# Kernel tuning notes

Measured on AMD Instinct MI355X. Metric: run time of the kernel, lower is better.

The kernel has to match this reference:

```python
"""Two-layer hybrid decoder trunk with parallel head groups (Hymba-style).

Each layer is a single mixer sub-layer with DeepNorm post-normalisation and
adaLN conditioning:
    mod = c @ w_ada + b_ada -> (shift, scale, gate)
    u   = x * (1 + scale) + shift
    h   = u @ w_in     (one combined projection, columns split among groups)
    o   = concat[DSA(4 heads), FoX(6 heads), NSA(6 heads)] * silu(g_path)
    x   = LayerNorm(ALPHA * x + (1 + gate) * (o @ w_out))
Inputs:  x (BATCH, SEQ, D_MODEL), c (BATCH, D_MODEL), per-layer weights with a
leading DEPTH axis.  Output: (BATCH, SEQ, D_MODEL).
"""
import jax, jax.numpy as jnp
from jax import lax

D_MODEL = 1024
BATCH = 8
SEQ = 2048
DEPTH = 2

HEAD_DIM = 64
DSA_HEADS = 4
DSA_TOPK = 256
IDX_HEADS = 8
IDX_DIM = 32
FOX_HEADS = 6
NSA_HEADS = 6
NSA_KV_GROUPS = 2
NSA_HPG = NSA_HEADS // NSA_KV_GROUPS
NSA_CMP_LEN = 32
NSA_CMP_STRIDE = 16
NSA_SEL_BLOCK = 64
NSA_SEL_N = 16
NSA_WINDOW = 512
NSA_Q_BLOCK = 64

Q_BLOCK = 128
ROPE_THETA = 10000.0
LN_EPS = 1e-5
ALPHA = (2.0 * DEPTH) ** 0.25
BETA = (8.0 * DEPTH) ** -0.25

DSA_W = DSA_HEADS * HEAD_DIM
FOX_W = FOX_HEADS * HEAD_DIM
NSA_W = NSA_HEADS * HEAD_DIM
NSA_KV_W = NSA_KV_GROUPS * HEAD_DIM
MIX_W = DSA_W + FOX_W + NSA_W

IN_SPLITS = (
    ("dsa_q", DSA_W), ("dsa_k", HEAD_DIM), ("dsa_v", HEAD_DIM),
    ("idx_q", IDX_HEADS * IDX_DIM), ("idx_k", IDX_DIM), ("idx_w", IDX_HEADS),
    ("fox_q", FOX_W), ("fox_k", FOX_W), ("fox_v", FOX_W), ("fox_f", FOX_HEADS),
    ("nsa_q", NSA_W),
    ("nsa_kc", NSA_KV_W), ("nsa_vc", NSA_KV_W),
    ("nsa_ks", NSA_KV_W), ("nsa_vs", NSA_KV_W),
    ("nsa_kw", NSA_KV_W), ("nsa_vw", NSA_KV_W),
    ("nsa_g", 3 * NSA_HEADS),
    ("gate", MIX_W),
)
IN_WIDTH = sum(w for _, w in IN_SPLITS)


def split_cols(h):
    out, off = {}, 0
    for name, w in IN_SPLITS:
        out[name] = h[..., off:off + w]
        off += w
    return out


def layer_norm(x, g, b):
    xf = x.astype(jnp.float32)
    mu = jnp.mean(xf, -1, keepdims=True)
    var = jnp.mean(jnp.square(xf - mu), -1, keepdims=True)
    return ((xf - mu) * lax.rsqrt(var + LN_EPS) * g + b).astype(x.dtype)


def rope(x, pos):
    half = x.shape[-1] // 2
    inv = ROPE_THETA ** (-jnp.arange(half, dtype=jnp.float32) / half)
    ang = pos.astype(jnp.float32)[:, None] * inv[None, :]
    cos = jnp.cos(ang)[:, None, :]
    sin = jnp.sin(ang)[:, None, :]
    x1, x2 = x[..., :half], x[..., half:]
    return jnp.concatenate([x1 * cos - x2 * sin, x1 * sin + x2 * cos], -1).astype(x.dtype)


def masked_softmax(s, mask):
    s = jnp.where(mask, s.astype(jnp.float32), -jnp.inf)
    m = jnp.max(s, -1, keepdims=True)
    m = jnp.where(jnp.isfinite(m), m, 0.0)
    e = jnp.where(mask, jnp.exp(s - m), 0.0)
    return e / jnp.maximum(jnp.sum(e, -1, keepdims=True), 1e-30)


def stack_blocks(out):
    nb, B, T, H, D = out.shape
    return out.transpose(1, 0, 2, 3, 4).reshape(B, nb * T, H, D)


def dsa_mixer(q, k, v, iq, ik, iw):
    B, S, H, D = q.shape
    topk = min(DSA_TOPK, S // 4)
    kpos = jnp.arange(S)
    scale = D ** -0.5
    gather = jax.vmap(lambda kb, ib: kb[ib])

    def block(i):
        t0 = i * Q_BLOCK
        tpos = t0 + jnp.arange(Q_BLOCK)
        qb = lax.dynamic_slice_in_dim(q, t0, Q_BLOCK, 1)
        iqb = lax.dynamic_slice_in_dim(iq, t0, Q_BLOCK, 1)
        iwb = lax.dynamic_slice_in_dim(iw, t0, Q_BLOCK, 1).astype(jnp.float32)
        isc = jnp.einsum("bthd,bsd->bths", iqb, ik).astype(jnp.float32)
        isc = jnp.einsum("bth,bths->bts", iwb, jax.nn.relu(isc))
        causal = kpos[None, :] <= tpos[:, None]
        isc = jnp.where(causal[None], isc, -jnp.inf)
        _, idx = lax.top_k(isc, topk)
        kg = gather(k, idx)
        vg = gather(v, idx)
        valid = idx <= tpos[None, :, None]
        s = jnp.einsum("bthd,btkd->bthk", qb, kg) * scale
        p = masked_softmax(s, valid[:, :, None, :])
        return jnp.einsum("bthk,btkd->bthd", p.astype(v.dtype), vg)

    return stack_blocks(lax.map(block, jnp.arange(S // Q_BLOCK)))


def fox_mixer(q, k, v, logf):
    B, S, H, D = q.shape
    cum = jnp.cumsum(logf.astype(jnp.float32), axis=1).transpose(0, 2, 1)
    kpos = jnp.arange(S)
    scale = D ** -0.5

    def block(i):
        t0 = i * Q_BLOCK
        tpos = t0 + jnp.arange(Q_BLOCK)
        qb = lax.dynamic_slice_in_dim(q, t0, Q_BLOCK, 1)
        cb = lax.dynamic_slice_in_dim(cum, t0, Q_BLOCK, 2)
        s = jnp.einsum("bthd,bshd->bhts", qb, k).astype(jnp.float32) * scale
        s = s + cb[:, :, :, None] - cum[:, :, None, :]
        causal = kpos[None, :] <= tpos[:, None]
        p = masked_softmax(s, causal)
        return jnp.einsum("bhts,bshd->bthd", p.astype(v.dtype), v)

    return stack_blocks(lax.map(block, jnp.arange(S // Q_BLOCK)))


def nsa_compress(kv, pe, w1, w2):
    B, S, G, D = kv.shape
    n_c = (S - NSA_CMP_LEN) // NSA_CMP_STRIDE + 1
    idx = jnp.arange(n_c)[:, None] * NSA_CMP_STRIDE + jnp.arange(NSA_CMP_LEN)[None, :]
    blocks = kv[:, idx] + pe[None, None, :, None, :]
    blocks = blocks.transpose(0, 1, 3, 2, 4).reshape(B, n_c, G, NSA_CMP_LEN * D)
    return jax.nn.silu(blocks @ w1) @ w2


def nsa_mixer(q, q_rot, kc, vc, ks, vs, kw, vw, gates):
    B, S, G, J, D = q.shape
    n_c = kc.shape[1]
    nsb = S // NSA_SEL_BLOCK
    n_sel = min(NSA_SEL_N, nsb)
    scale = D ** -0.5
    cstart = jnp.arange(n_c) * NSA_CMP_STRIDE
    cend = cstart + NSA_CMP_LEN - 1
    bstart = jnp.arange(nsb) * NSA_SEL_BLOCK
    overlap = ((cstart[:, None] < bstart[None, :] + NSA_SEL_BLOCK)
               & (cstart[:, None] + NSA_CMP_LEN > bstart[None, :])).astype(jnp.float32)
    ks_t = ks.transpose(0, 2, 1, 3)
    vs_t = vs.transpose(0, 2, 1, 3)
    pad = ((0, 0), (NSA_WINDOW, 0), (0, 0), (0, 0))
    kw_pad = jnp.pad(kw, pad)
    vw_pad = jnp.pad(vw, pad)
    gather = jax.vmap(jax.vmap(lambda kk, ii: kk[ii]))
    jb = jnp.arange(nsb)
    tok_off = jnp.arange(NSA_SEL_BLOCK)

    def block(i):
        T = NSA_Q_BLOCK
        t0 = i * T
        tpos = t0 + jnp.arange(T)
        qb = lax.dynamic_slice_in_dim(q, t0, T, 1)
        qrb = lax.dynamic_slice_in_dim(q_rot, t0, T, 1)
        gb = lax.dynamic_slice_in_dim(gates, t0, T, 1)
        s = jnp.einsum("btgjd,bcgd->bgjtc", qb, kc) * scale
        p_cmp = masked_softmax(s, cend[None, :] <= tpos[:, None])
        o_cmp = jnp.einsum("bgjtc,bcgd->btgjd", p_cmp.astype(vc.dtype), vc)
        score = jnp.einsum("bgjtc,cn->bgtn", p_cmp, overlap)
        cur = tpos // NSA_SEL_BLOCK
        forced = (jb[None, :] == 0) | (jb[None, :] == cur[:, None]) | (jb[None, :] == cur[:, None] - 1)
        future = bstart[None, :] > tpos[:, None]
        score = jnp.where(forced, jnp.inf, jnp.where(future, -jnp.inf, score))
        _, blk = lax.top_k(score, n_sel)
        tok = (blk[..., None] * NSA_SEL_BLOCK + tok_off).reshape(B, G, T, n_sel * NSA_SEL_BLOCK)
        kg = gather(ks_t, tok)
        vg = gather(vs_t, tok)
        s = jnp.einsum("btgjd,bgtnd->bgjtn", qrb, kg) * scale
        p = masked_softmax(s, (tok <= tpos[None, None, :, None])[:, :, None])
        o_slc = jnp.einsum("bgjtn,bgtnd->btgjd", p.astype(vs.dtype), vg)
        kwb = lax.dynamic_slice_in_dim(kw_pad, t0, NSA_WINDOW + T, 1)
        vwb = lax.dynamic_slice_in_dim(vw_pad, t0, NSA_WINDOW + T, 1)
        kpos = t0 - NSA_WINDOW + jnp.arange(NSA_WINDOW + T)
        wmask = ((kpos[None, :] <= tpos[:, None]) & (kpos[None, :] > tpos[:, None] - NSA_WINDOW)
                 & (kpos[None, :] >= 0))
        s = jnp.einsum("btgjd,bkgd->bgjtk", qrb, kwb) * scale
        p = masked_softmax(s, wmask)
        o_win = jnp.einsum("bgjtk,bkgd->btgjd", p.astype(vw.dtype), vwb)
        o = (gb[:, :, 0, :, :, None] * o_cmp + gb[:, :, 1, :, :, None] * o_slc
             + gb[:, :, 2, :, :, None] * o_win)
        return o.reshape(B, T, G * J, D)

    return stack_blocks(lax.map(block, jnp.arange(S // NSA_Q_BLOCK)))


def hybrid_layer(x, c, w_ada, b_ada, w_in, b_f, cmp_pe, cmp_w1, cmp_w2, w_out, ln_g, ln_b):
    B, S, _ = x.shape
    pos = jnp.arange(S)
    shift, scale, gate = jnp.split(c @ w_ada + b_ada, 3, axis=-1)
    u = x * (1.0 + scale[:, None, :]) + shift[:, None, :]
    h = split_cols(u @ w_in)

    dq = rope(h["dsa_q"].reshape(B, S, DSA_HEADS, HEAD_DIM), pos)
    dk = rope(h["dsa_k"][:, :, None, :], pos)[:, :, 0]
    iq = rope(h["idx_q"].reshape(B, S, IDX_HEADS, IDX_DIM), pos)
    ik = rope(h["idx_k"][:, :, None, :], pos)[:, :, 0]
    iw = h["idx_w"] * (IDX_HEADS ** -0.5)
    o_dsa = dsa_mixer(dq, dk, h["dsa_v"], iq, ik, iw)

    fq = h["fox_q"].reshape(B, S, FOX_HEADS, HEAD_DIM)
    fk = h["fox_k"].reshape(B, S, FOX_HEADS, HEAD_DIM)
    fv = h["fox_v"].reshape(B, S, FOX_HEADS, HEAD_DIM)
    logf = jax.nn.log_sigmoid(h["fox_f"].astype(jnp.float32) + b_f)
    o_fox = fox_mixer(fq, fk, fv, logf)

    kvs = lambda name: h[name].reshape(B, S, NSA_KV_GROUPS, HEAD_DIM)
    nq = h["nsa_q"].reshape(B, S, NSA_HEADS, HEAD_DIM)
    nq_rot = rope(nq, pos)
    kc = nsa_compress(kvs("nsa_kc"), cmp_pe[0], cmp_w1[0], cmp_w2[0])
    vc = nsa_compress(kvs("nsa_vc"), cmp_pe[1], cmp_w1[1], cmp_w2[1])
    ks = rope(kvs("nsa_ks"), pos)
    kw = rope(kvs("nsa_kw"), pos)
    gates = jax.nn.sigmoid(h["nsa_g"].reshape(B, S, 3, NSA_KV_GROUPS, NSA_HPG))
    grp = lambda t: t.reshape(B, S, NSA_KV_GROUPS, NSA_HPG, HEAD_DIM)
    o_nsa = nsa_mixer(grp(nq), grp(nq_rot), kc, vc, ks, kvs("nsa_vs"), kw, kvs("nsa_vw"), gates)

    mix = jnp.concatenate([o_dsa.reshape(B, S, DSA_W), o_fox.reshape(B, S, FOX_W),
                           o_nsa.reshape(B, S, NSA_W)], axis=-1)
    y = (mix * jax.nn.silu(h["gate"])) @ w_out
    return layer_norm(ALPHA * x + (1.0 + gate[:, None, :]) * y, ln_g, ln_b)


def setup_inputs(seed: int = 0) -> dict:
    key = jax.random.key(seed)
    ks = jax.random.split(key, 12)
    D = D_MODEL
    L = NSA_CMP_LEN
    nrm = lambda k, shape, s: jax.random.normal(k, shape, jnp.float32) * s
    return {
        "x": nrm(ks[0], (BATCH, SEQ, D), 1.0),
        "c": nrm(ks[1], (BATCH, D), 1.0),
        "w_ada": nrm(ks[2], (DEPTH, D, 3 * D), 0.1 * D ** -0.5),
        "b_ada": nrm(ks[3], (DEPTH, 3 * D), 0.01),
        "w_in": nrm(ks[4], (DEPTH, D, IN_WIDTH), D ** -0.5),
        "b_f": jax.random.uniform(ks[5], (DEPTH, FOX_HEADS), jnp.float32, 1.0, 4.0),
        "cmp_pe": nrm(ks[6], (DEPTH, 2, L, HEAD_DIM), 0.1),
        "cmp_w1": nrm(ks[7], (DEPTH, 2, L * HEAD_DIM, HEAD_DIM), (L * HEAD_DIM) ** -0.5),
        "cmp_w2": nrm(ks[8], (DEPTH, 2, HEAD_DIM, HEAD_DIM), HEAD_DIM ** -0.5),
        "w_out": nrm(ks[9], (DEPTH, MIX_W, D), BETA * MIX_W ** -0.5),
        "ln_g": 1.0 + nrm(ks[10], (DEPTH, D), 0.01),
        "ln_b": nrm(ks[11], (DEPTH, D), 0.01),
    }


def reference(x, c, w_ada, b_ada, w_in, b_f, cmp_pe, cmp_w1, cmp_w2, w_out, ln_g, ln_b):
    for l in range(DEPTH):
        x = hybrid_layer(x, c, w_ada[l], b_ada[l], w_in[l], b_f[l], cmp_pe[l], cmp_w1[l],
                         cmp_w2[l], w_out[l], ln_g[l], ln_b[l])
    return x
```

## Files before the change

kernel.hip:

```cpp
#include <hip/hip_runtime.h>
#include <hip/hip_cooperative_groups.h>
#include <stdint.h>
#include <stdio.h>
namespace cg = cooperative_groups;

#define DEV __device__ __forceinline__
typedef unsigned short bf16_t;
typedef short bf16x8 __attribute__((ext_vector_type(8)));
typedef short s16x4 __attribute__((ext_vector_type(4)));
typedef float f32x16 __attribute__((ext_vector_type(16)));
typedef float f32x4 __attribute__((ext_vector_type(4)));
typedef float f32x2 __attribute__((ext_vector_type(2)));
typedef unsigned u32x4 __attribute__((ext_vector_type(4)));
typedef unsigned u32x2 __attribute__((ext_vector_type(2)));
typedef short v4i16_t __attribute__((ext_vector_type(4)));
#define LDSAS __attribute__((address_space(3)))

constexpr int NB = 8, S = 2048, DM = 1024, NTOK = NB * S;
constexpr int HP = 4160, UP = 1088, WP = 1088, ZP = 1056, W1P = 2112;
constexpr int C_DSAQ = 0, C_DSAK = 256, C_DSAV = 320, C_IDXQ = 384, C_IDXK = 640, C_MISC = 672, C_FOXQ = 704, C_FOXK = 1088, C_FOXV = 1472,
              C_NSAQ = 1856, C_KC = 2240, C_VC = 2368, C_KS = 2496, C_VS = 2624, C_KW = 2752, C_VW = 2880, C_GATE = 3008;
constexpr float LOG2E = 1.4426950408889634f;
constexpr float QS = 0.125f * LOG2E;
constexpr float ALPHA = 1.4142135623730951f;
constexpr float NEG_INF = -__builtin_huge_valf();

constexpr size_t WS_CTRL = 0;
constexpr size_t WS_MOD = 16384;
constexpr size_t WS_CS64 = WS_MOD + 2 * 8 * 3072 * 4;
constexpr size_t WS_CS32 = WS_CS64 + 2048 * 32 * 8;
constexpr size_t WS_WINT = WS_CS32 + 2048 * 16 * 8;
constexpr size_t WS_WOUTT = WS_WINT + (size_t)2 * 4096 * WP * 2;
constexpr size_t WS_W1T = WS_WOUTT + (size_t)2 * 1024 * WP * 2;
constexpr size_t WS_U = WS_W1T + (size_t)2 * 2 * 64 * W1P * 2;
constexpr size_t WS_MIX = WS_U + (size_t)NTOK * UP * 2;
constexpr size_t WS_QROT = WS_MIX + (size_t)NTOK * UP * 2;
constexpr size_t WS_IW = WS_QROT + (size_t)NTOK * 384 * 2;
constexpr size_t WS_GSIG = WS_IW + (size_t)NTOK * 8 * 4;
constexpr size_t WS_LOGF = WS_GSIG + (size_t)NTOK * 20 * 4;
constexpr size_t WS_KC = WS_LOGF + (size_t)8 * 6 * 2048 * 4;
constexpr size_t WS_VC = WS_KC + (size_t)8 * 2 * 128 * 64 * 2;
constexpr size_t WS_H = WS_VC + (size_t)8 * 2 * 128 * 64 * 2;
constexpr size_t WS_END = WS_H + (size_t)NTOK * HP * 2;
static_assert(WS_END <= (size_t)256 * 1024 * 1024, "workspace");

constexpr int SMEM_BYTES = 78848;

struct Params {
    const float *x, *c, *w_ada, *b_ada, *w_in, *b_f, *cmp_pe, *cmp_w1, *cmp_w2, *w_out, *ln_g, *ln_b;
    float* out; char* ws;
};

#define OPAQUE_V(x) asm volatile("" : "+v"(x))
#define CR(r) (((r) & 3) + 8 * ((r) >> 2))
DEV int crow(int r, int h) { return (r & 3) + 8 * (r >> 2) + 4 * h; }
typedef __bf16 bf16x2_t __attribute__((ext_vector_type(2)));
DEV unsigned cvt_pk(float lo, float hi) { const f32x2 v = {lo, hi}; return __builtin_bit_cast(unsigned, __builtin_convertvector(v, bf16x2_t)); }
DEV float bf_lo(unsigned v) { return __uint_as_float(v << 16); }
DEV float bf_hi(unsigned v) { return __uint_as_float(v & 0xffff0000u); }
DEV f32x16 mfma(bf16x8 a, bf16x8 b, f32x16 c) { return __builtin_amdgcn_mfma_f32_32x32x16_bf16(a, b, c, 0, 0, 0); }
DEV float fexp2(float x) { return __builtin_amdgcn_exp2f(x); }
DEV s16x4 vtr(const char* p) { return __builtin_bit_cast(s16x4, __builtin_amdgcn_ds_read_tr16_b64_v4i16((LDSAS v4i16_t*)p)); }
DEV bf16x8 cat4(s16x4 a, s16x4 b) { bf16x8 r; r[0] = a[0]; r[1] = a[1]; r[2] = a[2]; r[3] = a[3]; r[4] = b[0]; r[5] = b[1]; r[6] = b[2]; r[7] = b[3]; return r; }
DEV u32x4 pack8(const float* v) { u32x4 r; r.x = cvt_pk(v[0], v[1]); r.y = cvt_pk(v[2], v[3]); r.z = cvt_pk(v[4], v[5]); r.w = cvt_pk(v[6], v[7]); return r; }
DEV float sigmoidf_(float v) { return 1.0f / (1.0f + __expf(-v)); }

DEV void sincos_acc(float a, float& sn, float& cs) {
    const float q = rintf(a * 0.6366197723675814f);
    float y = fmaf(-q, 1.5703125f, a); y = fmaf(-q, 4.837512969970703125e-4f, y); y = fmaf(-q, 7.54978995489188216e-8f, y);
    const float z = y * y;
    const float sp = y + y * z * (-1.6666654611e-1f + z * (8.3321608736e-3f + z * (-1.9515295891e-4f)));
    const float cp = 1.0f + z * (-0.5f + z * (4.166664568298827e-2f + z * (-1.388731625493765e-3f + z * 2.443315711809948e-5f)));
    const int qi = ((int)q) & 3;
    sn = (qi == 0) ? sp : (qi == 1) ? cp : (qi == 2) ? -sp : -cp;
    cs = (qi == 0) ? cp : (qi == 1) ? -sp : (qi == 2) ? -cp : sp;
}

DEV int win_srccol(int n) {
    if (n < 672) return n;
    if (n < 704) { const int j = n - 672; return j < 8 ? 672 + j : (j < 14 ? 1832 + (j - 8) : 2990 + (j - 14)); }
    if (n < 1856) return 680 + (n - 704);
    if (n < 3008) return 1838 + (n - 1856);
    if (n < 4032) return n;
    return -1;
}
DEV void transpose_unit(const float* __restrict__ src, int ldsrc, bf16_t* __restrict__ dst, int ldd, int n0, int k0, bool winmap, char* smem) {
    float* t = (float*)smem;
    int tid_ = threadIdx.x; OPAQUE_V(tid_); const int tid = tid_;
    {
        const int nn = tid & 63, n = n0 + nn; const int sc = winmap ? win_srccol(n) : n;
#pragma unroll
        for (int i = 0; i < 16; ++i) { const int kk = (tid >> 6) + 4 * i; t[kk * 65 + nn] = sc >= 0 ? src[(size_t)(k0 + kk) * ldsrc + sc] : 0.f; }
    }
    __syncthreads();
    {
        const int nn = tid >> 2, kq = tid & 3; float v[16];
#pragma unroll
        for (int j = 0; j < 16; ++j) v[j] = t[(kq * 16 + j) * 65 + nn];
        u32x4* d = (u32x4*)(dst + (size_t)(n0 + nn) * ldd + k0 + kq * 16);
        d[0] = pack8(v); d[1] = pack8(v + 8);
    }
    __syncthreads();
}
DEV void mod_unit(const Params& p, int L, int cgi, char* smem) {
    float* cs = (float*)smem;
    float* red = (float*)(smem + 32768);
    int tid_ = threadIdx.x; OPAQUE_V(tid_); const int tid = tid_;
#pragma unroll
    for (int i = 0; i < 32; ++i) cs[tid + 256 * i] = p.c[tid + 256 * i];
    __syncthreads();
    const int cc = tid & 31, kk = tid >> 5, col = cgi * 32 + cc;
    float acc[8];
#pragma unroll
    for (int b = 0; b < 8; ++b) acc[b] = 0.f;
    const float* w = p.w_ada + ((size_t)L * 1024 + kk * 128) * 3072 + col;
#pragma unroll 8
    for (int k = 0; k < 128; ++k) {
        const float wv = w[(size_t)k * 3072];
#pragma unroll
        for (int b = 0; b < 8; ++b) acc[b] = fmaf(cs[b * 1024 + kk * 128 + k], wv, acc[b]);
    }
#pragma unroll
    for (int b = 0; b < 8; ++b) red[(kk * 8 + b) * 32 + cc] = acc[b];
    __syncthreads();
    {
        const int b = tid >> 5; float s = p.b_ada[L * 3072 + col];
#pragma unroll
        for (int k2 = 0; k2 < 8; ++k2) s += red[(k2 * 8 + b) * 32 + cc];
        ((float*)(p.ws + WS_MOD))[(L * 8 + b) * 3072 + col] = s;
    }
    __syncthreads();
}
DEV void phase_prep(const Params& p, char* smem) {
    constexpr int N_MOD = 192, N_TAB = 384, N_WIN = 2048, N_WOUT = 512, N_W1 = 128;
    constexpr int TOT = N_MOD + N_TAB + N_WIN + N_WOUT + N_W1;
    for (int u = blockIdx.x; u < TOT; u += gridDim.x) {
        int v = u;
        if (v < N_MOD) { mod_unit(p, v / 96, v % 96, smem); continue; }
        v -= N_MOD;
        if (v < N_TAB) {
            int tx_ = threadIdx.x; OPAQUE_V(tx_); const int idx = v * 256 + tx_;
            if (idx < 65536) {
                const int pos = idx >> 5, i = idx & 31; const float inv = powf(10000.0f, -(float)i / 32.0f);
                float sn, cs; sincos_acc((float)pos * inv, sn, cs);
                ((f32x2*)(p.ws + WS_CS64))[idx] = (f32x2){cs, sn};
            } else {
                const int id2 = idx - 65536; const int pos = id2 >> 4, i = id2 & 15; const float inv = powf(10000.0f, -(float)i / 16.0f);
                float sn, cs; sincos_acc((float)pos * inv, sn, cs);
                ((f32x2*)(p.ws + WS_CS32))[id2] = (f32x2){cs, sn};
            }
            continue;
        }
        v -= N_TAB;
        if (v < N_WIN) { const int L = v >> 10, r = v & 1023, nt = r >> 4, kt = r & 15;
            transpose_unit(p.w_in + (size_t)L * 1024 * 4032, 4032, (bf16_t*)(p.ws + WS_WINT) + (size_t)L * 4096 * WP, WP, nt * 64, kt * 64, true, smem); continue; }
        v -= N_WIN;
        if (v < N_WOUT) { const int L = v >> 8, r = v & 255, nt = r >> 4, kt = r & 15;
            transpose_unit(p.w_out + (size_t)L * 1024 * 1024, 1024, (bf16_t*)(p.ws + WS_WOUTT) + (size_t)L * 1024 * WP, WP, nt * 64, kt * 64, false, smem); continue; }
        v -= N_WOUT;
        { const int lk = v >> 5, kt = v & 31;
            transpose_unit(p.cmp_w1 + (size_t)lk * 2048 * 64, 64, (bf16_t*)(p.ws + WS_W1T) + (size_t)lk * 64 * W1P, W1P, 0, kt * 64, false, smem); }
    }
}

DEV void phase_u1(const Params& p) {
    const float* mod = (const float*)(p.ws + WS_MOD);
    bf16_t* U = (bf16_t*)(p.ws + WS_U);
    for (int u = blockIdx.x; u < 2048; u += gridDim.x) {
        int tx_ = threadIdx.x; OPAQUE_V(tx_);
#pragma unroll
        for (int i = 0; i < 4; ++i) {
            const int e = tx_ + 256 * i, row = 8 * u + (e >> 7), c8 = (e & 127) * 8, b = row >> 11;
            const f32x4* xp = (const f32x4*)(p.x + (size_t)row * 1024 + c8);
            const f32x4* sh = (const f32x4*)(mod + (size_t)b * 3072 + c8);
            const f32x4* sc = (const f32x4*)(mod + (size_t)b * 3072 + 1024 + c8);
            float v[8];
#pragma unroll
            for (int q = 0; q < 2; ++q) { const f32x4 xv = xp[q], s1 = sc[q], s0 = sh[q];
#pragma unroll
                for (int k = 0; k < 4; ++k) v[4 * q + k] = fmaf(xv[k], 1.0f + s1[k], s0[k]); }
            *(u32x4*)(U + (size_t)row * UP + c8) = pack8(v);
        }
    }
}

constexpr int KP = 72, CTP = 132;
DEV void gemm_kloop(const bf16_t* __restrict__ X, int ldx, const bf16_t* __restrict__ W, int ldw, int K, int m0, int n0, char* smem, f32x16 (&acc)[2][2], int tid) {
    const int lane = tid & 63, w = __builtin_amdgcn_readfirstlane(tid >> 6), wm = w >> 1, wn = w & 1, r32 = lane & 31, h = lane >> 5;
    const bf16_t* xg[2]; const bf16_t* wg[2];
#pragma unroll
    for (int i = 0; i < 2; ++i) { const int row = 16 * (2 * w + i) + (lane >> 2), kc = (lane & 3) ^ ((row >> 2) & 3);
        xg[i] = X + (size_t)(m0 + row) * ldx + kc * 8; wg[i] = W + (size_t)(n0 + row) * ldw + kc * 8; }
#define GEMM_STAGE(kt) do { const int st_ = ((kt) & 3) * 16384; _Pragma("unroll") for (int i = 0; i < 2; ++i) { \
        __builtin_amdgcn_global_load_lds((const unsigned*)(xg[i] + (kt) * 32), (LDSAS unsigned*)(smem + st_ + (2 * w + i) * 1024), 16, 0, 0); \
        __builtin_amdgcn_global_load_lds((const unsigned*)(wg[i] + (kt) * 32), (LDSAS unsigned*)(smem + st_ + 8192 + (2 * w + i) * 1024), 16, 0, 0); } } while (0)
#pragma unroll
    for (int i = 0; i < 2; ++i)
#pragma unroll
        for (int j = 0; j < 2; ++j)
#pragma unroll
            for (int r = 0; r < 16; ++r) acc[i][j][r] = 0.f;
    const int nk = K / 32;
    int offA[2], offB[2];
#pragma unroll
    for (int i = 0; i < 2; ++i) { const int ra = wm * 64 + 32 * i + r32, rb = wn * 64 + 32 * i + r32;
        offA[i] = 8192 + ra * 64 + ((h ^ ((ra >> 2) & 3)) << 4); offB[i] = rb * 64 + ((h ^ ((rb >> 2) & 3)) << 4); }
    GEMM_STAGE(0); GEMM_STAGE(1); GEMM_STAGE(2);
    for (int kt = 0; kt < nk; ++kt) {
        if (kt + 2 < nk) asm volatile("s_waitcnt vmcnt(8)" ::: "memory");
        else if (kt + 1 < nk) asm volatile("s_waitcnt vmcnt(4)" ::: "memory");
        else asm volatile("s_waitcnt vmcnt(0)" ::: "memory");
        __builtin_amdgcn_s_barrier();
        asm volatile("" ::: "memory");
        if (kt + 3 < nk) GEMM_STAGE(kt + 3);
        const char* st = smem + (kt & 3) * 16384;
#pragma unroll
        for (int s2 = 0; s2 < 2; ++s2) {
            bf16x8 a[2], b[2];
#pragma unroll
            for (int i = 0; i < 2; ++i) { a[i] = *(const bf16x8*)(st + (offA[i] ^ (s2 << 5))); b[i] = *(const bf16x8*)(st + (offB[i] ^ (s2 << 5))); }
#pragma unroll
            for (int i = 0; i < 2; ++i)
#pragma unroll
                for (int j = 0; j < 2; ++j) acc[i][j] = mfma(a[i], b[j], acc[i][j]);
        }
    }
#undef GEMM_STAGE
    __syncthreads();
}
DEV void acc_to_ct(const f32x16 (&acc)[2][2], char* smem, int tid) {
    const int lane = tid & 63, w = __builtin_amdgcn_readfirstlane(tid >> 6), wm = w >> 1, wn = w & 1, r32 = lane & 31, h = lane >> 5;
    float* Ct = (float*)smem;
#pragma unroll
    for (int i = 0; i < 2; ++i)
#pragma unroll
        for (int j = 0; j < 2; ++j)
#pragma unroll
            for (int a = 0; a < 4; ++a) {
                f32x4 v = {acc[i][j][4 * a], acc[i][j][4 * a + 1], acc[i][j][4 * a + 2], acc[i][j][4 * a + 3]};
                *(f32x4*)(Ct + (wn * 64 + 32 * j + r32) * CTP + wm * 64 + 32 * i + 8 * a + 4 * h) = v;
            }
    __syncthreads();
}

constexpr int CSP = 136;
DEV float silu_fast(float a) { return a * __builtin_amdgcn_rcpf(1.0f + fexp2(-LOG2E * a)); }
DEV void cs_store4(bf16_t* Cs, int row, int col, float a, float b, float c, float d) { u32x2 v; v.x = cvt_pk(a, b); v.y = cvt_pk(c, d); *(u32x2*)(Cs + row * CSP + col) = v; }
DEV void phase_gemm_in(const Params& p, int L, char* smem) {
    const bf16_t* U = (const bf16_t*)(p.ws + WS_U);
    const bf16_t* W = (const bf16_t*)(p.ws + WS_WINT) + (size_t)L * 4096 * WP;
    bf16_t* H = (bf16_t*)(p.ws + WS_H);
    bf16_t* Cs = (bf16_t*)smem;
    for (int u = blockIdx.x; u < 4096; u += gridDim.x) {
        int tid_ = threadIdx.x; OPAQUE_V(tid_); const int tid = tid_;
        const int lane = tid & 63, w = __builtin_amdgcn_readfirstlane(tid >> 6), wm = w >> 1, wn = w & 1, r32 = lane & 31, h = lane >> 5;
        const int mt = u >> 5, nt = u & 31, m0 = mt * 128, c64 = 2 * nt + wm;
        f32x16 acc[2][2];
        gemm_kloop(U, UP, W, WP, 1024, m0, nt * 128, smem, acc, tid);
        const bool is_rope64 = c64 <= 4 || (c64 >= 29 && c64 <= 34) || c64 == 39 || c64 == 40 || c64 == 43 || c64 == 44;
        const bool is_nsaq = c64 >= 29 && c64 <= 34;
        f32x16 rot0[2], rot1[2];
#pragma unroll
        for (int j = 0; j < 2; ++j) {
            const int trow = 64 * wn + 32 * j + r32, token = m0 + trow, pos = token & 2047;
            f32x16& A0 = acc[0][j]; f32x16& A1 = acc[1][j];
            if (is_rope64) {
                const float sc = (c64 <= 3 || is_nsaq) ? QS : 1.0f;
                const f32x2* ct = (const f32x2*)(p.ws + WS_CS64) + pos * 32 + 4 * h;
#pragma unroll
                for (int a = 0; a < 4; ++a) {
                    const f32x4 c01 = *(const f32x4*)(ct + 8 * a), c23 = *(const f32x4*)(ct + 8 * a + 2);
                    const float cs_[4] = {c01[0], c01[2], c23[0], c23[2]}, sn_[4] = {c01[1], c01[3], c23[1], c23[3]};
#pragma unroll
                    for (int k = 0; k < 4; ++k) { const float x1 = A0[4 * a + k], x2 = A1[4 * a + k];
                        const float o1 = (x1 * cs_[k] - x2 * sn_[k]) * sc, o2 = (x1 * sn_[k] + x2 * cs_[k]) * sc;
                        if (is_nsaq) { rot0[j][4 * a + k] = o1; rot1[j][4 * a + k] = o2; A0[4 * a + k] = x1 * sc; A1[4 * a + k] = x2 * sc; }
                        else { A0[4 * a + k] = o1; A1[4 * a + k] = o2; } }
                }
            } else if ((c64 >= 6 && c64 <= 10)) {
                const f32x2* ct = (const f32x2*)(p.ws + WS_CS32) + pos * 16 + 4 * h;
#pragma unroll
                for (int a = 0; a < 2; ++a) {
                    const f32x4 c01 = *(const f32x4*)(ct + 8 * a), c23 = *(const f32x4*)(ct + 8 * a + 2);
                    const float cs_[4] = {c01[0], c01[2], c23[0], c23[2]}, sn_[4] = {c01[1], c01[3], c23[1], c23[3]};
#pragma unroll
                    for (int k = 0; k < 4; ++k) {
                        { const float x1 = A0[4 * a + k], x2 = A0[4 * (a + 2) + k]; A0[4 * a + k] = x1 * cs_[k] - x2 * sn_[k]; A0[4 * (a + 2) + k] = x1 * sn_[k] + x2 * cs_[k]; }
                        if (c64 != 10) { const float x1 = A1[4 * a + k], x2 = A1[4 * (a + 2) + k]; A1[4 * a + k] = x1 * cs_[k] - x2 * sn_[k]; A1[4 * (a + 2) + k] = x1 * sn_[k] + x2 * cs_[k]; }
                    }
                }
                if (c64 == 10) {
                    const int b = token >> 11;
                    float* iw = (float*)(p.ws + WS_IW) + (size_t)token * 8 + 4 * h;
                    *(f32x4*)iw = (f32x4){A1[0], A1[1], A1[2], A1[3]} * 0.35355339059327373f;
                    float* lf = (float*)(p.ws + WS_LOGF) + (size_t)b * 6 * 2048 + pos; float* gs = (float*)(p.ws + WS_GSIG) + (size_t)token * 20;
#pragma unroll
                    for (int a = 1; a < 4; ++a)
#pragma unroll
                        for (int k = 0; k < 4; ++k) {
                            const int f = 8 * a + k;
                            const float v = A1[4 * a + k];
                            if (a == 1) {
                                if (h == 0 || k < 2) { const int e = 4 * h + k; const float x = v + p.b_f[L * 6 + e]; lf[(size_t)e * 2048] = fminf(x, 0.f) - log1pf(expf(-fabsf(x))); }
                                else gs[k - 2] = 1.0f / (1.0f + expf(-v));
                            } else gs[f + 4 * h - 14] = 1.0f / (1.0f + expf(-v));
                        }
                }
            } else {
                const bool isq = (c64 >= 11 && c64 <= 16), silu = c64 >= 47;
#pragma unroll
                for (int r = 0; r < 16; ++r) {
                    if (silu) { A0[r] = silu_fast(A0[r]); A1[r] = silu_fast(A1[r]); }
                    else if (isq) { A0[r] *= QS; A1[r] *= QS; }
                }
            }
#pragma unroll
            for (int a = 0; a < 4; ++a) {
                cs_store4(Cs, trow, 64 * wm + 8 * a + 4 * h, A0[4 * a], A0[4 * a + 1], A0[4 * a + 2], A0[4 * a + 3]);
                cs_store4(Cs, trow, 64 * wm + 32 + 8 * a + 4 * h, A1[4 * a], A1[4 * a + 1], A1[4 * a + 2], A1[4 * a + 3]);
            }
        }
        __syncthreads();
#pragma unroll
        for (int it = 0; it < 8; ++it) { const int row = (tid >> 4) + 16 * it, ch = tid & 15;
            *(u32x4*)(H + (size_t)(m0 + row) * HP + nt * 128 + ch * 8) = *(const u32x4*)(Cs + row * CSP + ch * 8); }
        if (nt >= 14 && nt <= 17) {
            __syncthreads();
            if (is_nsaq) {
#pragma unroll
                for (int j = 0; j < 2; ++j) { const int trow = 64 * wn + 32 * j + r32;
#pragma unroll
                    for (int a = 0; a < 4; ++a) {
                        cs_store4(Cs, trow, 64 * wm + 8 * a + 4 * h, rot0[j][4 * a], rot0[j][4 * a + 1], rot0[j][4 * a + 2], rot0[j][4 * a + 3]);
                        cs_store4(Cs, trow, 64 * wm + 32 + 8 * a + 4 * h, rot1[j][4 * a], rot1[j][4 * a + 1], rot1[j][4 * a + 2], rot1[j][4 * a + 3]);
                    } }
            }
            __syncthreads();
            bf16_t* QR = (bf16_t*)(p.ws + WS_QROT);
#pragma unroll
            for (int it = 0; it < 8; ++it) { const int row = (tid >> 4) + 16 * it, ch = tid & 15; const int cc = 2 * nt + (ch >> 3);
                if (cc >= 29 && cc <= 34) *(u32x4*)(QR + (size_t)(m0 + row) * 384 + (cc - 29) * 64 + (ch & 7) * 8) = *(const u32x4*)(Cs + row * CSP + ch * 8); }
        }
        __syncthreads();
    }
}
DEV void phase_out(const Params& p, int L, char* smem) {
    const bf16_t* A = (const bf16_t*)(p.ws + WS_MIX);
    const bf16_t* W = (const bf16_t*)(p.ws + WS_WOUTT) + (size_t)L * 1024 * WP;
    float* Z = (float*)(p.ws + WS_H);
    const float* mod = (const float*)(p.ws + WS_MOD) + (size_t)L * 8 * 3072;
    for (int u = blockIdx.x; u < 1024; u += gridDim.x) {
        const int mt = u >> 3, nt = u & 7, m0 = mt * 128, n0 = nt * 128;
        int tx_ = threadIdx.x; OPAQUE_V(tx_);
        { f32x16 acc[2][2]; gemm_kloop(A, UP, W, WP, 1024, m0, n0, smem, acc, tx_); acc_to_ct(acc, smem, tx_); }
        const float* Ct = (const float*)smem;
#pragma unroll
        for (int i = 0; i < 16; ++i) {
            const int item = tx_ + 256 * i, row = item >> 5, c4 = (item & 31) * 4, token = m0 + row, b = token >> 11;
            const f32x4 y = *(const f32x4*)(Ct + row * CTP + c4);
            const f32x4 g = *(const f32x4*)(mod + (size_t)b * 3072 + 2048 + n0 + c4);
            f32x4 z;
#pragma unroll
            for (int k = 0; k < 4; ++k) z[k] = (1.0f + g[k]) * y[k];
            *(f32x4*)(Z + (size_t)token * ZP + n0 + c4) = z;
        }
        __syncthreads();
    }
}
DEV void phase_ln(const Params& p, int L) {
    const float* Z = (const float*)(p.ws + WS_H);
    const float* xin = L == 0 ? p.x : p.out;
    const float* mod = (const float*)(p.ws + WS_MOD) + (size_t)8 * 3072;
    bf16_t* U = (bf16_t*)(p.ws + WS_U);
    for (int u = blockIdx.x; u < 1024; u += gridDim.x) {
        int tx_ = threadIdx.x; OPAQUE_V(tx_);
        const int lane = tx_ & 63, w = __builtin_amdgcn_readfirstlane(tx_ >> 6);
        for (int rr = 0; rr < 4; ++rr) {
            const int row = u * 16 + w * 4 + rr, b = row >> 11;
            f32x4 v[4]; float s = 0.f;
#pragma unroll
            for (int i = 0; i < 4; ++i) { const f32x4 xv = *(const f32x4*)(xin + (size_t)row * 1024 + 256 * i + 4 * lane);
                v[i] = *(const f32x4*)(Z + (size_t)row * ZP + 256 * i + 4 * lane) + ALPHA * xv; s += (v[i][0] + v[i][1]) + (v[i][2] + v[i][3]); }
#pragma unroll
            for (int o = 32; o >= 1; o >>= 1) s += __shfl_xor(s, o);
            const float mean = s * (1.0f / 1024.0f); float q = 0.f;
#pragma unroll
            for (int i = 0; i < 4; ++i)
#pragma unroll
                for (int k = 0; k < 4; ++k) { const float d = v[i][k] - mean; q = fmaf(d, d, q); }
#pragma unroll
            for (int o = 32; o >= 1; o >>= 1) q += __shfl_xor(q, o);
            const float rstd = rsqrtf(q * (1.0f / 1024.0f) + 1e-5f);
#pragma unroll
            for (int i = 0; i < 4; ++i) {
                const int col = 256 * i + 4 * lane;
                const f32x4 g = *(const f32x4*)(p.ln_g + L * 1024 + col), bb = *(const f32x4*)(p.ln_b + L * 1024 + col);
                f32x4 o;
#pragma unroll
                for (int k = 0; k < 4; ++k) o[k] = (v[i][k] - mean) * rstd * g[k] + bb[k];
                *(f32x4*)(p.out + (size_t)row * 1024 + col) = o;
                if (L == 0) {
                    const f32x4 sh = *(const f32x4*)(mod + (size_t)b * 3072 + col), sc = *(const f32x4*)(mod + (size_t)b * 3072 + 1024 + col);
                    u32x2 pk; pk.x = cvt_pk(fmaf(o[0], 1.0f + sc[0], sh[0]), fmaf(o[1], 1.0f + sc[1], sh[1])); pk.y = cvt_pk(fmaf(o[2], 1.0f + sc[2], sh[2]), fmaf(o[3], 1.0f + sc[3], sh[3]));
                    *(u32x2*)(U + (size_t)row * UP + col) = pk;
                }
            }
        }
    }
}

constexpr int KT_BYTES = 64 * KP * 2, VT_BYTES = 8192;
struct KVRegs { u32x4 k[2], v[2]; };
DEV void kv_load(KVRegs& r, const bf16_t* __restrict__ kg, const bf16_t* __restrict__ vg, size_t pitch, int tid) {
#pragma unroll
    for (int i = 0; i < 2; ++i) { const int c = tid + 256 * i, row = c >> 3, ch = c & 7;
        r.k[i] = *(const u32x4*)(kg + (size_t)row * pitch + ch * 8); r.v[i] = *(const u32x4*)(vg + (size_t)row * pitch + ch * 8); }
}
DEV void kv_store(const KVRegs& r, char* ksm, char* vsm, int tid) {
#pragma unroll
    for (int i = 0; i < 2; ++i) { const int c = tid + 256 * i, row = c >> 3, ch = c & 7;
        *(u32x4*)(ksm + (row * KP + ch * 8) * 2) = r.k[i];
        *(u32x4*)(vsm + (ch >> 2) * 4096 + row * 64 + (ch & 3) * 16) = r.v[i]; }
}
DEV void load_qf(const bf16_t* q  , int h, bf16x8* qf) {
#pragma unroll
    for (int s = 0; s < 4; ++s) qf[s] = *(const bf16x8*)(q + 16 * s + 8 * h);
}
DEV void qk_tile(const char* ksm, const bf16x8* qf, int r32, int h, f32x16& s0, f32x16& s1) {
#pragma unroll
    for (int r = 0; r < 16; ++r) { s0[r] = 0.f; s1[r] = 0.f; }
#pragma unroll
    for (int s = 0; s < 4; ++s) {
        const bf16x8 a0 = *(const bf16x8*)(ksm + (r32 * KP + 16 * s + 8 * h) * 2);
        const bf16x8 a1 = *(const bf16x8*)(ksm + ((32 + r32) * KP + 16 * s + 8 * h) * 2);
        s0 = mfma(a0, qf[s], s0); s1 = mfma(a1, qf[s], s1);
    }
}
DEV void pv_tile(const char* vsm, int kofs, const f32x16& pt, int lane, f32x16& o0, f32x16& o1) {
    const int h = lane >> 5;
    const char* vb = vsm + ((lane >> 4) & 1) * 32 + (lane & 3) * 8 + (4 * h + ((lane & 15) >> 2) + kofs) * 64;
#pragma unroll
    for (int sp = 0; sp < 2; ++sp) {
        bf16x8 pb;
        { u32x4 t; t.x = cvt_pk(pt[8 * sp], pt[8 * sp + 1]); t.y = cvt_pk(pt[8 * sp + 2], pt[8 * sp + 3]); t.z = cvt_pk(pt[8 * sp + 4], pt[8 * sp + 5]); t.w = cvt_pk(pt[8 * sp + 6], pt[8 * sp + 7]); pb = __builtin_bit_cast(bf16x8, t); }
        const bf16x8 a0 = cat4(vtr(vb + (16 * sp) * 64), vtr(vb + (16 * sp + 8) * 64));
        const bf16x8 a1 = cat4(vtr(vb + 4096 + (16 * sp) * 64), vtr(vb + 4096 + (16 * sp + 8) * 64));
        o0 = mfma(a0, pb, o0); o1 = mfma(a1, pb, o1);
    }
}
DEV void flash_update(f32x16& s0, f32x16& s1, float& m, float& l, f32x16& o0, f32x16& o1, const char* vsm, int lane) {
    float mx = NEG_INF;
#pragma unroll
    for (int r = 0; r < 16; ++r) mx = fmaxf(mx, fmaxf(s0[r], s1[r]));
    mx = fmaxf(mx, __shfl_xor(mx, 32));
    const float mn = fmaxf(m, mx), mu = (mn == NEG_INF) ? 0.f : mn;
    const float alpha = fexp2(m - mu);
    m = mn;
    float ps = 0.f;
#pragma unroll
    for (int r = 0; r < 16; ++r) { s0[r] = fexp2(s0[r] - mu); s1[r] = fexp2(s1[r] - mu); ps += s0[r] + s1[r]; }
    l = fmaf(l, alpha, ps);
#pragma unroll
    for (int r = 0; r < 16; ++r) { o0[r] *= alpha; o1[r] *= alpha; }
    pv_tile(vsm, 0, s0, lane, o0, o1);
    pv_tile(vsm, 32, s1, lane, o0, o1);
}
DEV f32x16 qk32(const char* kbase, const bf16x8* qf, int r32, int h) {
    f32x16 s;
#pragma unroll
    for (int r = 0; r < 16; ++r) s[r] = 0.f;
#pragma unroll
    for (int k = 0; k < 4; ++k) { const bf16x8 a = *(const bf16x8*)(kbase + (r32 * KP + 16 * k + 8 * h) * 2); s = mfma(a, qf[k], s); }
    return s;
}
DEV void flash_update32(f32x16& s, float& m, float& l, f32x16& o0, f32x16& o1, const char* vsm, int kofs, int hstride, int lane) {
    float mx = NEG_INF;
#pragma unroll
    for (int r = 0; r < 16; ++r) mx = fmaxf(mx, s[r]);
    mx = fmaxf(mx, __shfl_xor(mx, 32));
    const float mn = fmaxf(m, mx), mu = (mn == NEG_INF) ? 0.f : mn;
    const float alpha = fexp2(m - mu);
    m = mn;
    float ps = 0.f;
#pragma unroll
    for (int r = 0; r < 16; ++r) { s[r] = fexp2(s[r] - mu); ps += s[r]; }
    l = fmaf(l, alpha, ps);
#pragma unroll
    for (int r = 0; r < 16; ++r) { o0[r] *= alpha; o1[r] *= alpha; }
    const int h = lane >> 5;
    const char* vb = vsm + ((lane >> 4) & 1) * 32 + (lane & 3) * 8 + (4 * h + ((lane & 15) >> 2) + kofs) * 64;
#pragma unroll
    for (int sp = 0; sp < 2; ++sp) {
        u32x4 t; t.x = cvt_pk(s[8 * sp], s[8 * sp + 1]); t.y = cvt_pk(s[8 * sp + 2], s[8 * sp + 3]); t.z = cvt_pk(s[8 * sp + 4], s[8 * sp + 5]); t.w = cvt_pk(s[8 * sp + 6], s[8 * sp + 7]);
        const bf16x8 pb = __builtin_bit_cast(bf16x8, t);
        const bf16x8 a0 = cat4(vtr(vb + (16 * sp) * 64), vtr(vb + (16 * sp + 8) * 64));
        const bf16x8 a1 = cat4(vtr(vb + hstride + (16 * sp) * 64), vtr(vb + hstride + (16 * sp + 8) * 64));
        o0 = mfma(a0, pb, o0); o1 = mfma(a1, pb, o1);
    }
}
DEV void qk_tile_c(const char* ksm, const bf16x8* qf, int r32, int h, const f32x16& c0, const f32x16& c1, f32x16& s0, f32x16& s1) {
    s0 = c0; s1 = c1;
#pragma unroll
    for (int s = 0; s < 4; ++s) {
        const bf16x8 a0 = *(const bf16x8*)(ksm + (r32 * KP + 16 * s + 8 * h) * 2);
        const bf16x8 a1 = *(const bf16x8*)(ksm + ((32 + r32) * KP + 16 * s + 8 * h) * 2);
        s0 = mfma(a0, qf[s], s0); s1 = mfma(a1, qf[s], s1);
    }
}
DEV float max3f(float a, float b, float c) { return fmaxf(fmaxf(a, b), c); }
struct FlashSt { float mref, l; bool unset; f32x16 o0, o1; };
DEV void flash_init(FlashSt& st) { st.mref = 0.f; st.l = 0.f; st.unset = true;
#pragma unroll
    for (int r = 0; r < 16; ++r) { st.o0[r] = 0.f; st.o1[r] = 0.f; } }
DEV bool flash_lazy(f32x16& s0, f32x16& s1, FlashSt& st, const char* vsm, int lane) {
    float mx = max3f(s0[0], s0[1], s1[0]);
#pragma unroll
    for (int r = 1; r < 16; r += 1) mx = (r & 1) ? max3f(mx, s0[r], s1[r]) : mx;
#pragma unroll
    for (int r = 2; r < 16; r += 2) mx = max3f(mx, s0[r], s1[r]);
    mx = fmaxf(mx, __shfl_xor(mx, 32));
    const bool fin = mx > NEG_INF;
    const bool need = fin && (st.unset || mx > 8.0f);
    bool moved = false;
    if (__any(need)) {
        const bool upd = fin && (st.unset || mx > 0.f);
        const float delta = upd ? mx : 0.f;
        const float alpha = st.unset ? 1.0f : fexp2(-delta);
        st.mref += delta; st.l *= alpha;
#pragma unroll
        for (int r = 0; r < 16; ++r) { st.o0[r] *= alpha; st.o1[r] *= alpha; s0[r] -= delta; s1[r] -= delta; }
        st.unset = st.unset && !fin;
        moved = true;
    }
    float ps = 0.f;
#pragma unroll
    for (int r = 0; r < 16; ++r) { s0[r] = fexp2(s0[r]); s1[r] = fexp2(s1[r]); ps += s0[r] + s1[r]; }
    st.l += ps;
    pv_tile(vsm, 0, s0, lane, st.o0, st.o1);
    pv_tile(vsm, 32, s1, lane, st.o0, st.o1);
    return moved;
}
DEV void fill16(f32x16& t, float v) {
#pragma unroll
    for (int r = 0; r < 16; ++r) t[r] = v; }
DEV void write_mix(const Params& p, size_t token, int mixcol0, const f32x16& o0, const f32x16& o1, int h) {
    const bf16_t* G = (const bf16_t*)(p.ws + WS_H) + token * HP + C_GATE + mixcol0;
    bf16_t* M = (bf16_t*)(p.ws + WS_MIX) + token * UP + mixcol0;
#pragma unroll
    for (int dt = 0; dt < 2; ++dt)
#pragma unroll
        for (int a = 0; a < 4; ++a) {
            const int d = 32 * dt + 8 * a + 4 * h;
            const u32x2 g = *(const u32x2*)(G + d);
            const f32x16& o = dt ? o1 : o0;
            u32x2 r; r.x = cvt_pk(o[4 * a] * bf_lo(g.x), o[4 * a + 1] * bf_hi(g.x)); r.y = cvt_pk(o[4 * a + 2] * bf_lo(g.y), o[4 * a + 3] * bf_hi(g.y));
            *(u32x2*)(M + d) = r;
        }
}

DEV void fox_unit(const Params& p, int b, int hh, int qb, char* smem) {
    char* ksm = smem; char* vsm = smem + KT_BYTES; float* cum = (float*)(smem + KT_BYTES + VT_BYTES);
    float* wtot = cum + 2048;
    int tid_ = threadIdx.x; OPAQUE_V(tid_); const int tid = tid_, lane = tid & 63, w = __builtin_amdgcn_readfirstlane(tid >> 6), r32 = lane & 31, h = lane >> 5;
    const int q0 = qb * 128, nneed = q0 + 128;
    const bf16_t* H = (const bf16_t*)(p.ws + WS_H) + (size_t)b * S * HP;
    {
        const float* lf = (const float*)(p.ws + WS_LOGF) + ((size_t)b * 6 + hh) * 2048;
        float v[8]; float s = 0.f;
        if (tid * 8 < nneed) { const f32x4 a = *(const f32x4*)(lf + tid * 8), c = *(const f32x4*)(lf + tid * 8 + 4);
            v[0] = a[0]; v[1] = a[1]; v[2] = a[2]; v[3] = a[3]; v[4] = c[0]; v[5] = c[1]; v[6] = c[2]; v[7] = c[3]; }
        else {
#pragma unroll
            for (int e = 0; e < 8; ++e) v[e] = 0.f; }
#pragma unroll
        for (int e = 0; e < 8; ++e) { s += v[e]; v[e] = s; }
        float inc = s;
#pragma unroll
        for (int o = 1; o < 64; o <<= 1) { const float t = __shfl_up(inc, o); if (lane >= o) inc += t; }
        if (lane == 63) wtot[w] = inc;
        __syncthreads();
        float base = inc - s;
        for (int k = 0; k < w; ++k) base += wtot[k];
        if (tid * 8 < nneed) {
#pragma unroll
            for (int e = 0; e < 8; ++e) cum[tid * 8 + e] = (base + v[e]) * LOG2E; }
        __syncthreads();
    }
    const int tq = q0 + 32 * w + r32;
    bf16x8 qf[4]; load_qf(H + (size_t)tq * HP + C_FOXQ + 64 * hh, h, qf);
    const float cb = cum[tq];
    FlashSt st; flash_init(st);
    const int ntiles = nneed / 64, mylast = (q0 + 32 * w + 31) >> 6, wt0 = q0 + 32 * w;
    KVRegs kvr; kv_load(kvr, H + (size_t)(ntiles - 1) * 64 * HP + C_FOXK + 64 * hh, H + (size_t)(ntiles - 1) * 64 * HP + C_FOXV + 64 * hh, HP, tid);
    for (int kt = ntiles - 1; kt >= 0; --kt) {
        __syncthreads();
        kv_store(kvr, ksm, vsm, tid);
        __syncthreads();
        if (kt > 0) kv_load(kvr, H + (size_t)(kt - 1) * 64 * HP + C_FOXK + 64 * hh, H + (size_t)(kt - 1) * 64 * HP + C_FOXV + 64 * hh, HP, tid);
        if (kt <= mylast) {
            const float cbm = cb - st.mref;
            f32x16 c0, c1;
#pragma unroll
            for (int a = 0; a < 4; ++a) {
                const f32x4 k0 = *(const f32x4*)(cum + kt * 64 + 8 * a + 4 * h), k1 = *(const f32x4*)(cum + kt * 64 + 32 + 8 * a + 4 * h);
#pragma unroll
                for (int k = 0; k < 4; ++k) { c0[4 * a + k] = cbm - k0[k]; c1[4 * a + k] = cbm - k1[k]; }
            }
            if (kt * 64 + 63 > wt0) {
                int lim = tq - 64 * kt - 4 * h; OPAQUE_V(lim);
#pragma unroll
                for (int r = 0; r < 16; ++r) { c0[r] = CR(r) <= lim ? c0[r] : NEG_INF; c1[r] = (CR(r) + 32) <= lim ? c1[r] : NEG_INF; }
            }
            f32x16 s0, s1; qk_tile_c(ksm, qf, r32, h, c0, c1, s0, s1);
            flash_lazy(s0, s1, st, vsm, lane);
        }
    }
    float l = st.l; l += __shfl_xor(l, 32);
    const float inv = 1.0f / l;
    f32x16 o0, o1;
#pragma unroll
    for (int r = 0; r < 16; ++r) { o0[r] = st.o0[r] * inv; o1[r] = st.o1[r] * inv; }
    write_mix(p, (size_t)b * S + tq, 256 + 64 * hh, o0, o1, h);
    __syncthreads();
}

constexpr int BMP = 65;
#ifndef DSA_REP_TOPK
#define DSA_REP_TOPK 1
#endif
#ifndef DSA_REP_IDX
#define DSA_REP_IDX 1
#endif
DEV unsigned ford(float f) { const unsigned u = __float_as_uint(f); return u ^ ((u >> 31) ? 0xffffffffu : 0x80000000u); }
constexpr int TK_NB = 256;
DEV unsigned funord(unsigned k) { return k ^ ((k >> 31) ? 0x80000000u : 0xffffffffu); }
DEV void topk_row(const float* sc, int n, unsigned* bmrow, unsigned* hist  , int lane) {
    const int nch = (n + 63) >> 6;
    if (n <= 256) {
        if (lane < 32) { const int lo = 64 * lane; unsigned long long msk = 0ull;
            if (lo < n) { const int c = n - lo; msk = c >= 64 ? ~0ull : ((1ull << c) - 1ull); }
            bmrow[2 * lane] = (unsigned)msk; bmrow[2 * lane + 1] = (unsigned)(msk >> 32); }
        return;
    }
    const float PINF = __builtin_huge_valf();
    float v[32]; float vmax = NEG_INF, vmin = PINF;
#pragma unroll
    for (int i = 0; i < 32; ++i) {
        v[i] = NEG_INF;
        if (i < nch) { v[i] = sc[64 * i + lane]; vmax = fmaxf(vmax, v[i]);
            if (i < nch - 1) vmin = fminf(vmin, v[i]); else vmin = fminf(vmin, v[i] == NEG_INF ? PINF : v[i]); }
    }
#pragma unroll
    for (int o = 32; o >= 1; o >>= 1) { vmax = fmaxf(vmax, __shfl_xor(vmax, o)); vmin = fminf(vmin, __shfl_xor(vmin, o)); }
    float Tf; bool tiecut = false; int need_eq = 0;
    if (!(vmax > vmin)) { Tf = vmax; tiecut = true; }
    else {
        const float scale = (float)(TK_NB - 1) / (vmax - vmin);
        int bn[32];
#pragma unroll
        for (int q = 0; q < TK_NB / 64; ++q) hist[64 * q + lane] = 0u;
        __builtin_amdgcn_wave_barrier();
#pragma unroll
        for (int i = 0; i < 32; ++i) { bn[i] = TK_NB - 1;
            if (i < nch) { int b = (int)((vmax - v[i]) * scale); b = b > TK_NB - 1 ? TK_NB - 1 : b; bn[i] = b; atomicAdd(&hist[b], 1u); } }
        __builtin_amdgcn_wave_barrier();
        unsigned hb[4]; unsigned sl = 0u;
#pragma unroll
        for (int q = 0; q < 4; ++q) { hb[q] = hist[4 * lane + q]; sl += hb[q]; }
        unsigned pre = sl;
#pragma unroll
        for (int o = 1; o < 64; o <<= 1) { const unsigned t = __shfl_up(pre, o); if (lane >= o) pre += t; }
        const unsigned long long ge = __ballot(pre >= 256u);
        const int Ls = __ffsll((long long)ge) - 1;
        int bstar = 4 * lane; unsigned abv = pre - sl;
        { unsigned cum = pre - sl; bool found = false;
#pragma unroll
          for (int q = 0; q < 4; ++q) { if (!found && cum + hb[q] >= 256u) { bstar = 4 * lane + q; abv = cum; found = true; } cum += hb[q]; } }
        bstar = __shfl(bstar, Ls); abv = __shfl(abv, Ls);
        const int need = 256 - (int)abv;
        const unsigned cntb = hist[bstar];
        __builtin_amdgcn_wave_barrier();
        unsigned T;
        if (cntb > (unsigned)TK_NB) {
            T = 0u;
            for (int bit = 31; bit >= 0; --bit) {
                const unsigned cand = T | (1u << bit); int cnt = 0;
#pragma unroll
                for (int i = 0; i < 32; ++i) if (i < nch) cnt += __popcll(__ballot(ford(v[i]) >= cand));
                if (cnt >= 256) T = cand;
            }
            tiecut = true;
        } else {
            int base = 0;
            const unsigned long long lt = (1ull << lane) - 1ull;
#pragma unroll
            for (int i = 0; i < 32; ++i) if (i < nch) {
                const bool isb = bn[i] == bstar;
                const unsigned long long bal = __ballot(isb);
                if (bal) { if (isb) hist[base + __popcll(bal & lt)] = ford(v[i]); base += __popcll(bal); }
            }
            __builtin_amdgcn_wave_barrier();
            unsigned c[TK_NB / 64];
#pragma unroll
            for (int q = 0; q < TK_NB / 64; ++q) c[q] = (64 * q + lane < (int)cntb) ? hist[64 * q + lane] : 0u;
            const int ncq = ((int)cntb + 63) >> 6;
            T = 0u;
            for (int bit = 31; bit >= 0; --bit) {
                const unsigned cand = T | (1u << bit); int cnt = 0;
#pragma unroll
                for (int q = 0; q < TK_NB / 64; ++q) if (q < ncq) cnt += __popcll(__ballot(c[q] >= cand));
                if (cnt >= need) T = cand;
            }
            int cgt = 0, ceq = 0;
#pragma unroll
            for (int q = 0; q < TK_NB / 64; ++q) if (q < ncq) { cgt += __popcll(__ballot(c[q] > T)); ceq += __popcll(__ballot(c[q] == T)); }
            need_eq = need - cgt;
            tiecut = ceq != need_eq;
            __builtin_amdgcn_wave_barrier();
        }
        Tf = __uint_as_float(funord(T));
    }
    if (!tiecut) {
#pragma unroll
        for (int i = 0; i < 32; ++i) { unsigned long long sm = 0ull; if (i < nch) sm = __ballot(v[i] >= Tf);
            bmrow[2 * i] = (unsigned)sm; bmrow[2 * i + 1] = (unsigned)(sm >> 32); }
    } else {
        int ngt = 0;
#pragma unroll
        for (int i = 0; i < 32; ++i) if (i < nch) ngt += __popcll(__ballot(v[i] > Tf));
        const int need = 256 - ngt; int running = 0;
        const unsigned long long lt = (1ull << lane) - 1ull;
#pragma unroll
        for (int i = 0; i < 32; ++i) {
            unsigned long long sm = 0ull;
            if (i < nch) {
                const bool eq = v[i] == Tf; const unsigned long long bal = __ballot(eq);
                const int pre = running + __popcll(bal & lt);
                const bool sel = (v[i] > Tf) || (eq && pre < need);
                running += __popcll(bal);
                sm = __ballot(sel);
            }
            bmrow[2 * i] = (unsigned)sm; bmrow[2 * i + 1] = (unsigned)(sm >> 32);
        }
    }
}
DEV void dsa_unit(const Params& p, int b, int qb, char* smem) {
    float* sc = (float*)smem;
    unsigned* bm = (unsigned*)(smem + 65536);
    unsigned* hist = (unsigned*)(smem + 65536 + 32 * BMP * 4) + __builtin_amdgcn_readfirstlane(threadIdx.x >> 6) * TK_NB;
    char* ksm = smem; char* vsm = smem + KT_BYTES;
    int tid_ = threadIdx.x; OPAQUE_V(tid_); const int tid = tid_, lane = tid & 63, w = __builtin_amdgcn_readfirstlane(tid >> 6), r32 = lane & 31, h = lane >> 5;
    const int t0 = qb * 32;
    const bf16_t* H = (const bf16_t*)(p.ws + WS_H) + (size_t)b * S * HP;
    const float* IW = (const float*)(p.ws + WS_IW) + (size_t)b * S * 8;
    for (int sb = 0; sb < 4; ++sb) {
        const int ts = t0 + 8 * sb, nkeys = ts + 8, nkt = ((nkeys + 63) >> 6) << 1;
        const int tl = 2 * ((r32 >> 2) & 1) + (r32 >> 4), head = ((r32 >> 3) & 1) * 4 + (r32 & 3);
        bf16x8 af[2][2]; f32x4 wv[2][4];
#pragma unroll
        for (int mt = 0; mt < 2; ++mt) {
#pragma unroll
            for (int ks = 0; ks < 2; ++ks) af[mt][ks] = *(const bf16x8*)(H + (size_t)(ts + 4 * mt + tl) * HP + C_IDXQ + 32 * head + 16 * ks + 8 * h);
#pragma unroll
            for (int a = 0; a < 4; ++a) wv[mt][a] = *(const f32x4*)(IW + (size_t)(ts + 4 * mt + 2 * h + (a >> 1)) * 8 + (a & 1) * 4);
        }
#pragma unroll 1
        for (int rep_ = 0; rep_ < DSA_REP_IDX; ++rep_) {
        bf16x8 bfn[2];
        if (w < nkt) {
#pragma unroll
            for (int ks = 0; ks < 2; ++ks) bfn[ks] = *(const bf16x8*)(H + (size_t)(32 * w + r32) * HP + C_IDXK + 16 * ks + 8 * h); }
        for (int kt = w; kt < nkt; kt += 4) {
            const int key = 32 * kt + r32;
            bf16x8 bf[2]; bf[0] = bfn[0]; bf[1] = bfn[1];
            if (kt + 4 < nkt) {
#pragma unroll
                for (int ks = 0; ks < 2; ++ks) bfn[ks] = *(const bf16x8*)(H + (size_t)(key + 128) * HP + C_IDXK + 16 * ks + 8 * h); }
#pragma unroll
            for (int mt = 0; mt < 2; ++mt) {
                f32x16 acc;
#pragma unroll
                for (int r = 0; r < 16; ++r) acc[r] = 0.f;
                acc = mfma(af[mt][0], bf[0], acc); acc = mfma(af[mt][1], bf[1], acc);
                float sA = 0.f, sB = 0.f;
#pragma unroll
                for (int a = 0; a < 2; ++a)
#pragma unroll
                    for (int k = 0; k < 4; ++k) { sA = fmaf(wv[mt][a][k], fmaxf(acc[4 * a + k], 0.f), sA); sB = fmaf(wv[mt][a + 2][k], fmaxf(acc[4 * (a + 2) + k], 0.f), sB); }
                const int rowA = 4 * mt + 2 * h, tokA = ts + rowA;
                sc[rowA * 2048 + key] = key <= tokA ? sA + 0.0f : NEG_INF;
                sc[(rowA + 1) * 2048 + key] = key <= tokA + 1 ? sB + 0.0f : NEG_INF;
            }
        }
        }
        __syncthreads();
#pragma unroll 1
        for (int rr = 0; rr < 2 * DSA_REP_TOPK; ++rr) { const int row = 2 * w + (rr & 1); topk_row(sc + row * 2048, ts + row + 1, bm + (8 * sb + row) * BMP, hist, lane); }
        __syncthreads();
    }
    const int tq = t0 + r32;
    bf16x8 qf[4]; load_qf(H + (size_t)tq * HP + C_DSAQ + 64 * w, h, qf);
    FlashSt st; flash_init(st);
    f32x16 negm; fill16(negm, 0.f);
    const int ntiles = ((t0 + 31) >> 6) + 1;
    KVRegs kvr; kv_load(kvr, H + C_DSAK, H + C_DSAV, HP, tid);
    for (int kt = 0; kt < ntiles; ++kt) {
        __syncthreads();
        kv_store(kvr, ksm, vsm, tid);
        __syncthreads();
        if (kt + 1 < ntiles) kv_load(kvr, H + (size_t)(kt + 1) * 64 * HP + C_DSAK, H + (size_t)(kt + 1) * 64 * HP + C_DSAV, HP, tid);
        f32x16 s0, s1; qk_tile_c(ksm, qf, r32, h, negm, negm, s0, s1);
        const unsigned w0 = bm[r32 * BMP + 2 * kt] >> (4 * h), w1 = bm[r32 * BMP + 2 * kt + 1] >> (4 * h);
#pragma unroll
        for (int r = 0; r < 16; ++r) { const int bit = (r & 3) + 8 * (r >> 2);
            s0[r] = ((w0 >> bit) & 1u) ? s0[r] : NEG_INF; s1[r] = ((w1 >> bit) & 1u) ? s1[r] : NEG_INF; }
        if (flash_lazy(s0, s1, st, vsm, lane)) fill16(negm, -st.mref);
    }
    float l = st.l; l += __shfl_xor(l, 32);
    const float inv = l > 0.f ? 1.0f / l : 0.f;
    f32x16 o0, o1;
#pragma unroll
    for (int r = 0; r < 16; ++r) { o0[r] = st.o0[r] * inv; o1[r] = st.o1[r] * inv; }
    write_mix(p, (size_t)b * S + tq, 64 * w, o0, o1, h);
    __syncthreads();
}

DEV void cmp_unit(const Params& p, int L, int kv, int b, int g, int cc, char* smem) {
    float* red = (float*)smem;
    float* hid = (float*)(smem + 32768);
    int tid_ = threadIdx.x; OPAQUE_V(tid_); const int tid = tid_, lane = tid & 63, w = __builtin_amdgcn_readfirstlane(tid >> 6), r32 = lane & 31, h = lane >> 5;
    const bf16_t* H = (const bf16_t*)(p.ws + WS_H) + (size_t)b * S * HP + (kv ? C_VC : C_KC) + 64 * g;
    const bf16_t* W1 = (const bf16_t*)(p.ws + WS_W1T) + (size_t)(L * 2 + kv) * 64 * W1P;
    const float* pe = p.cmp_pe + (size_t)(L * 2 + kv) * 32 * 64;
    int c = cc * 32 + r32; if (c > 126) c = 126;
    f32x16 acc[2];
#pragma unroll
    for (int r = 0; r < 16; ++r) { acc[0][r] = 0.f; acc[1][r] = 0.f; }
#pragma unroll 4
    for (int ks = w * 32; ks < w * 32 + 32; ++ks) {
        const int li = ks >> 2, d0 = (ks & 3) * 16 + 8 * h;
        const u32x4 raw = *(const u32x4*)(H + (size_t)(16 * c + li) * HP + d0);
        const f32x4 p0 = *(const f32x4*)(pe + li * 64 + d0), p1 = *(const f32x4*)(pe + li * 64 + d0 + 4);
        u32x4 t; t.x = cvt_pk(bf_lo(raw.x) + p0[0], bf_hi(raw.x) + p0[1]); t.y = cvt_pk(bf_lo(raw.y) + p0[2], bf_hi(raw.y) + p0[3]);
        t.z = cvt_pk(bf_lo(raw.z) + p1[0], bf_hi(raw.z) + p1[1]); t.w = cvt_pk(bf_lo(raw.w) + p1[2], bf_hi(raw.w) + p1[3]);
        const bf16x8 a = __builtin_bit_cast(bf16x8, t);
#pragma unroll
        for (int nt = 0; nt < 2; ++nt) { const bf16x8 bw = *(const bf16x8*)(W1 + (size_t)(32 * nt + r32) * W1P + 16 * ks + 8 * h); acc[nt] = mfma(a, bw, acc[nt]); }
    }
#pragma unroll
    for (int nt = 0; nt < 2; ++nt)
#pragma unroll
        for (int r = 0; r < 16; ++r) red[(w * 32 + crow(r, h)) * 64 + 32 * nt + r32] = acc[nt][r];
    __syncthreads();
#pragma unroll
    for (int i = 0; i < 8; ++i) { const int e = tid + 256 * i; const float v = red[e] + red[2048 + e] + red[4096 + e] + red[6144 + e]; hid[e] = v / (1.0f + __expf(-v)); }
    __syncthreads();
    {
        const int cl = tid >> 3, n2 = (tid & 7) * 8; const float* w2 = p.cmp_w2 + (size_t)(L * 2 + kv) * 64 * 64;
        float o[8];
#pragma unroll
        for (int e = 0; e < 8; ++e) o[e] = 0.f;
        for (int n = 0; n < 64; ++n) { const float hv = hid[cl * 64 + n]; const f32x4 wa = *(const f32x4*)(w2 + n * 64 + n2), wb = *(const f32x4*)(w2 + n * 64 + n2 + 4);
#pragma unroll
            for (int e = 0; e < 4; ++e) { o[e] = fmaf(hv, wa[e], o[e]); o[4 + e] = fmaf(hv, wb[e], o[4 + e]); } }
        const int cg_ = cc * 32 + cl;
        if (cg_ >= 127) {
#pragma unroll
            for (int e = 0; e < 8; ++e) o[e] = 0.f; }
        bf16_t* dst = (bf16_t*)(p.ws + (kv ? WS_VC : WS_KC)) + ((size_t)(b * 2 + g) * 128 + cg_) * 64 + n2;
        *(u32x4*)dst = pack8(o);
    }
    __syncthreads();
}

constexpr int KC_BYTES = 128 * KP * 2;
DEV void nsa_unit(const Params& p, int b, int g, int qb, int j, char* smem) {
    char* kcs = smem;
    char* vcs = smem + KC_BYTES;
    char* ksm = smem + KC_BYTES + 16384;
    char* vsm = ksm + KT_BYTES;
    float* scr = (float*)(vsm + VT_BYTES);
    unsigned* uni = (unsigned*)(scr + 4 * 32 * 33);
    int tid_ = threadIdx.x; OPAQUE_V(tid_); const int tid = tid_, lane = tid & 63, w = __builtin_amdgcn_readfirstlane(tid >> 6), r32 = lane & 31, h = lane >> 5;
    const int q0 = qb * 128, tq = q0 + 32 * w + r32;
    const bf16_t* H = (const bf16_t*)(p.ws + WS_H) + (size_t)b * S * HP;
    {
        const bf16_t* kc = (const bf16_t*)(p.ws + WS_KC) + (size_t)(b * 2 + g) * 128 * 64;
        const bf16_t* vc = (const bf16_t*)(p.ws + WS_VC) + (size_t)(b * 2 + g) * 128 * 64;
#pragma unroll
        for (int i = 0; i < 4; ++i) { const int c = tid + 256 * i, row = c >> 3, ch = c & 7;
            *(u32x4*)(kcs + (row * KP + ch * 8) * 2) = *(const u32x4*)(kc + row * 64 + ch * 8);
            *(u32x4*)(vcs + (ch >> 2) * 8192 + row * 64 + (ch & 3) * 16) = *(const u32x4*)(vc + row * 64 + ch * 8); }
    }
    __syncthreads();
    const int clim_ = tq >= 31 ? ((tq - 31) >> 4) : -1;
    const int climh = (clim_ > 126 ? 126 : clim_) - 4 * h;
    float B4[16], E[16];
#pragma unroll
    for (int i = 0; i < 16; ++i) { B4[i] = 0.f; E[i] = 0.f; }
#pragma unroll 1
    for (int jj = 0; jj < 3; ++jj) {
        bf16x8 qf[4]; load_qf(H + (size_t)tq * HP + C_NSAQ + 64 * (3 * g + jj), h, qf);
        float mrun = NEG_INF, lrun = 0.f;
#pragma unroll
        for (int n = 0; n < 4; ++n) {
            f32x16 st = qk32(kcs + n * 32 * KP * 2, qf, r32, h);
            float mx = NEG_INF;
            int lim = climh; OPAQUE_V(lim);
#pragma unroll
            for (int r = 0; r < 16; ++r) { st[r] = (32 * n + CR(r)) <= lim ? st[r] : NEG_INF; mx = fmaxf(mx, st[r]); }
            const float mn = fmaxf(mrun, mx), mu = mn == NEG_INF ? 0.f : mn;
            float ps = 0.f;
#pragma unroll
            for (int r = 0; r < 16; ++r) ps += fexp2(st[r] - mu);
            lrun = fmaf(lrun, fexp2(mrun - mu), ps); mrun = mn;
            __builtin_amdgcn_sched_barrier(0);
        }
        const float mo = __shfl_xor(mrun, 32), lo = __shfl_xor(lrun, 32);
        const float M = fmaxf(mrun, mo), Mu = M == NEG_INF ? 0.f : M;
        const float Lt = lrun * fexp2(mrun - Mu) + lo * fexp2(mo - Mu);
        const float inv = 1.0f / fmaxf(Lt, 1e-30f);
#pragma unroll
        for (int n = 0; n < 4; ++n) {
            f32x16 st = qk32(kcs + n * 32 * KP * 2, qf, r32, h);
            int lim = climh; OPAQUE_V(lim);
#pragma unroll
            for (int a = 0; a < 4; ++a) {
                float pr[4];
#pragma unroll
                for (int k = 0; k < 4; ++k) pr[k] = (32 * n + 8 * a + k) <= lim ? fexp2(st[4 * a + k] - Mu) * inv : 0.f;
                B4[4 * n + a] += (pr[0] + pr[1]) + (pr[2] + pr[3]); E[4 * n + a] += pr[3];
            }
            __builtin_amdgcn_sched_barrier(0);
        }
    }
    {
        float* my = scr + (w * 32 + r32) * 33;
#pragma unroll
        for (int i = 0; i < 16; ++i) { const float eo = __shfl_xor(E[i], 32); E[i] = eo; }
#pragma unroll
        for (int i = 0; i < 16; ++i) { const float prev = h ? E[i] : (i > 0 ? E[i - 1] : 0.f); my[2 * i + h] = B4[i] + prev; }
    }
    __builtin_amdgcn_wave_barrier();
    unsigned sel;
    {
        const float* my = scr + (w * 32 + r32) * 33; const int cur = tq >> 6;
        float v[32];
#pragma unroll
        for (int n = 0; n < 32; ++n) { float s_ = my[n]; const bool forced = (n == 0) || (n == cur) || (n == cur - 1); const bool fut = 64 * n > tq;
            v[n] = forced ? __builtin_huge_valf() : (fut ? NEG_INF : s_); }
        unsigned mk = 0u;
#pragma unroll
        for (int i = 0; i < 32; ++i) {
            int rank = 0;
#pragma unroll
            for (int n = 0; n < 32; ++n) { if (n < i) rank += (v[n] >= v[i]) ? 1 : 0; else if (n > i) rank += (v[n] > v[i]) ? 1 : 0; }
            if (rank < 16 && 64 * i <= tq) mk |= 1u << i;
        }
        sel = mk;
    }
    unsigned wsel = sel;
#pragma unroll
    for (int o = 16; o >= 1; o >>= 1) wsel |= __shfl_xor(wsel, o);
    if (lane == 0) uni[w] = wsel;
    __syncthreads();
    const unsigned bsel = uni[0] | uni[1] | uni[2] | uni[3];
    const float* gs = (const float*)(p.ws + WS_GSIG) + ((size_t)b * S + tq) * 20;
    const float g0 = gs[0 * 6 + g * 3 + j], g1 = gs[1 * 6 + g * 3 + j], g2 = gs[2 * 6 + g * 3 + j];
    f32x16 ot0, ot1;
    {
        bf16x8 qf[4]; load_qf(H + (size_t)tq * HP + C_NSAQ + 64 * (3 * g + j), h, qf);
        float m = NEG_INF, l = 0.f; f32x16 o0, o1;
#pragma unroll
        for (int r = 0; r < 16; ++r) { o0[r] = 0.f; o1[r] = 0.f; }
#pragma unroll 1
        for (int n = 0; n < 4; ++n) {
            f32x16 st = qk32(kcs + n * 32 * KP * 2, qf, r32, h);
            int lim = climh - 32 * n; OPAQUE_V(lim);
#pragma unroll
            for (int r = 0; r < 16; ++r) st[r] = CR(r) <= lim ? st[r] : NEG_INF;
            flash_update32(st, m, l, o0, o1, vcs, 32 * n, 8192, lane);
        }
        l += __shfl_xor(l, 32);
        const float sc_ = l > 0.f ? g0 / l : 0.f;
#pragma unroll
        for (int r = 0; r < 16; ++r) { ot0[r] = o0[r] * sc_; ot1[r] = o1[r] * sc_; }
    }
    bf16x8 qr[4]; load_qf((const bf16_t*)(p.ws + WS_QROT) + ((size_t)b * S + tq) * 384 + 64 * (3 * g + j), h, qr);
    {
        FlashSt st; flash_init(st);
        f32x16 negm; fill16(negm, 0.f);
        unsigned rem = bsel;
        KVRegs kvr; kv_load(kvr, H + C_KS + 64 * g, H + C_VS + 64 * g, HP, tid);
        const int wt0 = q0 + 32 * w;
        while (rem) {
            const int nb = __ffs(rem) - 1; rem &= rem - 1u;
            __syncthreads();
            kv_store(kvr, ksm, vsm, tid);
            __syncthreads();
            if (rem) { const int nx = __ffs(rem) - 1; kv_load(kvr, H + (size_t)nx * 64 * HP + C_KS + 64 * g, H + (size_t)nx * 64 * HP + C_VS + 64 * g, HP, tid); }
            if ((wsel >> nb) & 1u) {
                f32x16 s0, s1; qk_tile_c(ksm, qr, r32, h, negm, negm, s0, s1);
                int lim = ((sel >> nb) & 1u) ? tq - 64 * nb - 4 * h : -1; OPAQUE_V(lim);
#pragma unroll
                for (int r = 0; r < 16; ++r) { s0[r] = CR(r) <= lim ? s0[r] : NEG_INF; s1[r] = (CR(r) + 32) <= lim ? s1[r] : NEG_INF; }
                if (flash_lazy(s0, s1, st, vsm, lane)) fill16(negm, -st.mref);
            }
        }
        float l = st.l; l += __shfl_xor(l, 32);
        const float sc_ = l > 0.f ? g1 / l : 0.f;
#pragma unroll
        for (int r = 0; r < 16; ++r) { ot0[r] = fmaf(st.o0[r], sc_, ot0[r]); ot1[r] = fmaf(st.o1[r], sc_, ot1[r]); }
    }
    {
        FlashSt st; flash_init(st);
        f32x16 negm; fill16(negm, 0.f);
        const int kfirst = q0 >= 512 ? (q0 - 512) >> 6 : 0, klast = (q0 + 127) >> 6;
        const int wt0 = q0 + 32 * w;
        const int wfirst = wt0 >= 511 ? (wt0 - 511) >> 6 : 0, wlast = (wt0 + 31) >> 6;
        KVRegs kvr; kv_load(kvr, H + (size_t)kfirst * 64 * HP + C_KW + 64 * g, H + (size_t)kfirst * 64 * HP + C_VW + 64 * g, HP, tid);
        for (int kt = kfirst; kt <= klast; ++kt) {
            __syncthreads();
            kv_store(kvr, ksm, vsm, tid);
            __syncthreads();
            if (kt < klast) kv_load(kvr, H + (size_t)(kt + 1) * 64 * HP + C_KW + 64 * g, H + (size_t)(kt + 1) * 64 * HP + C_VW + 64 * g, HP, tid);
            if (kt >= wfirst && kt <= wlast) {
                f32x16 s0, s1; qk_tile_c(ksm, qr, r32, h, negm, negm, s0, s1);
                if (!(64 * kt + 63 <= wt0 && 64 * kt > wt0 + 31 - 512)) {
                    int lim = tq - 64 * kt - 4 * h; OPAQUE_V(lim);
#pragma unroll
                    for (int r = 0; r < 16; ++r) { s0[r] = (unsigned)(lim - CR(r)) < 512u ? s0[r] : NEG_INF; s1[r] = (unsigned)(lim - CR(r) - 32) < 512u ? s1[r] : NEG_INF; }
                }
                if (flash_lazy(s0, s1, st, vsm, lane)) fill16(negm, -st.mref);
            }
        }
        float l = st.l; l += __shfl_xor(l, 32);
        const float sc_ = l > 0.f ? g2 / l : 0.f;
#pragma unroll
        for (int r = 0; r < 16; ++r) { ot0[r] = fmaf(st.o0[r], sc_, ot0[r]); ot1[r] = fmaf(st.o1[r], sc_, ot1[r]); }
    }
    write_mix(p, (size_t)b * S + tq, 640 + 64 * (3 * g + j), ot0, ot1, h);
    __syncthreads();
}


#define XB_TMO      128
#define XB_XCNT(j)  (256  + 64 * (j))
#define XB_XSUB(j)  (1280 + 64 * (j))
#define XB_XGEN(j)  (2304 + 64 * (j))
#define XB_TOP      3328
#define XB_TOPGEN   3392
#define XCD_BAR_WORDS 3456
#define XB_SPIN_CAP (1u << 22)
DEV unsigned xb_ld(unsigned* p) { return __hip_atomic_load(p, __ATOMIC_RELAXED, __HIP_MEMORY_SCOPE_AGENT); }
DEV unsigned xb_add(unsigned* p, unsigned v) { return __hip_atomic_fetch_add(p, v, __ATOMIC_RELAXED, __HIP_MEMORY_SCOPE_AGENT); }
DEV unsigned xb_xcc_id() { return (unsigned)__builtin_amdgcn_s_getreg((3 << 11) | 20) & 0xFu; }
#define XB_SPIN(cond, bar) do { unsigned _sp = 0; while (cond) { __builtin_amdgcn_s_sleep(1); \
    if ((++_sp & 255u) == 0u) { if (xb_ld(&(bar)[XB_TMO])) break; if (_sp > XB_SPIN_CAP) { atomicAdd(&(bar)[XB_TMO], 1u); break; } } } } while (0)
struct XcdBarrier { unsigned* bar; unsigned x; volatile LDSAS unsigned* st; };
DEV XcdBarrier xcd_barrier_post(unsigned* bar, volatile LDSAS unsigned* st) {
    XcdBarrier b; b.bar = bar; b.x = xb_xcc_id(); b.st = st;
    if (threadIdx.x == 0) (void)xb_add(&bar[XB_XCNT(b.x)], 1u);
    return b;
}
DEV void xcd_barrier_complete(unsigned* bar, unsigned x, unsigned& nloc, unsigned& nx) {
    const unsigned G = gridDim.x * gridDim.y * gridDim.z;
    unsigned sum, cnt, mine, sp = 0u;
    for (;;) {
        sum = 0u; cnt = 0u; mine = 0u;
#pragma unroll
        for (unsigned j = 0; j < 16; ++j) { const unsigned c = xb_ld(&bar[XB_XCNT(j)]); sum += c; cnt += (c > 0u) ? 1u : 0u; mine = (j == x) ? c : mine; }
        if (sum == G) break;
        __builtin_amdgcn_s_sleep(1);
        if ((++sp & 255u) == 0u) { if (xb_ld(&bar[XB_TMO])) break; if (sp > XB_SPIN_CAP) { atomicAdd(&bar[XB_TMO], 1u); break; } }
    }
    nloc = mine > 0u ? mine : 1u; nx = cnt > 0u ? cnt : 1u;
}
DEV void xcd_barrier(const XcdBarrier& b) {
    asm volatile("s_waitcnt vmcnt(0)" ::: "memory");
    __syncthreads();
    if (threadIdx.x == 0) {
        unsigned* bar = b.bar;
        __builtin_amdgcn_s_waitcnt(0);
        unsigned nloc = b.st[0], nx = b.st[1];
        if (nloc == 0u) { xcd_barrier_complete(bar, b.x, nloc, nx); b.st[0] = nloc; b.st[1] = nx; }
        const unsigned old = xb_add(&bar[XB_XSUB(b.x)], 1u);
        const unsigned gen = old / nloc;
        if (old + 1u == (gen + 1u) * nloc) {
            __builtin_amdgcn_fence(__ATOMIC_RELEASE, "agent");
            asm volatile("s_waitcnt vmcnt(0)" ::: "memory");
            const unsigned og = xb_add(&bar[XB_TOP], 1u);
            const unsigned tg = og / nx;
            if (og + 1u == (tg + 1u) * nx) xb_add(&bar[XB_TOPGEN], 1u);
            else XB_SPIN(xb_ld(&bar[XB_TOPGEN]) == tg, bar);
            __builtin_amdgcn_fence(__ATOMIC_ACQUIRE, "agent");
            xb_add(&bar[XB_XGEN(b.x)], 1u);
            asm volatile("s_waitcnt vmcnt(0)" ::: "memory");
        } else {
            XB_SPIN(xb_ld(&bar[XB_XGEN(b.x)]) == gen, bar);
            __builtin_amdgcn_fence(__ATOMIC_ACQUIRE, "agent");
            asm volatile("s_waitcnt vmcnt(0)" ::: "memory");
        }
    }
    __syncthreads();
}
DEV int grab_unit(unsigned* ctr, char* smem) {
    volatile LDSAS unsigned* st = (volatile LDSAS unsigned*)(smem + SMEM_BYTES - 16);
    __syncthreads();
    if (threadIdx.x == 0) st[2] = __hip_atomic_fetch_add(ctr, 1u, __ATOMIC_RELAXED, __HIP_MEMORY_SCOPE_AGENT);
    __syncthreads();
    return (int)st[2];
}
DEV void phase_mid(const Params& p, int L, char* smem, unsigned* ctr, int tmask = 7) {
    constexpr int N_CMP = 128, N_TOT = 128 + 512 + 768;
    for (;;) {
        const int u = grab_unit(ctr, smem);
        if (u >= N_TOT) break;
        int v = u;
        if (v < 256) { const int qb = 63 - (v >> 3), b = v & 7; if (tmask & 1) dsa_unit(p, b, qb, smem); continue; }
        v -= 256;
        if (v < N_CMP) { const int kv = v & 1, g = (v >> 1) & 1, cc = (v >> 2) & 3, b = v >> 4; if (tmask & 4) cmp_unit(p, L, kv, b, g, cc, smem); continue; }
        v -= N_CMP;
        const int sI = 15 - (v >> 6), r = v & 63;
        if (r < 48) { if (tmask & 2) fox_unit(p, r / 6, r % 6, sI, smem); }
        else { const int r2 = r - 48, qb = 2 * sI + 1 - (r2 >> 3), b = r2 & 7; if (tmask & 1) dsa_unit(p, b, qb, smem); }
    }
}
DEV void phase_nsa(const Params& p, char* smem, unsigned* ctr) {
    for (;;) {
        const int u = grab_unit(ctr, smem);
        if (u >= 768) break;
        const int qb = 15 - u / 48, r = u % 48, b = r / 6, g = (r % 6) / 3, j = r % 3;
        nsa_unit(p, b, g, qb, j, smem);
    }
}
#ifndef PHASE_MASK
#define PHASE_MASK 0xffff
#endif
DEV void run_phase(const Params& p, int ph, char* smem, int rep = 0) {
    unsigned* ctr = (unsigned*)(p.ws + WS_CTRL) + 3584 + 16 * (ph + 12 * rep);
    if (ph == 0) { if (PHASE_MASK & 1) phase_prep(p, smem); return; }
    if (ph == 1) { if (PHASE_MASK & 2) phase_u1(p); return; }
    const int L = (ph - 2) / 5, k = (ph - 2) % 5;
    if (k == 0) { if (PHASE_MASK & 4) phase_gemm_in(p, L, smem); }
    else if (k == 1) { if (PHASE_MASK & 8) phase_mid(p, L, smem, ctr); }
    else if (k == 2) { if (PHASE_MASK & 16) phase_nsa(p, smem, ctr); }
    else if (k == 3) { if (PHASE_MASK & 32) phase_out(p, L, smem); }
    else { if (PHASE_MASK & 64) phase_ln(p, L); }
}
constexpr int N_PHASES = 12;

#ifndef REPEAT_KIND
#define REPEAT_KIND -1
#endif
DEV int phase_kind(int ph) { return ph < 2 ? ph : 2 + (ph - 2) % 5; }
template <bool COOP>
__global__ void __launch_bounds__(256, 2) mega(Params p, int ph_lo, int ph_hi) {
    extern __shared__ __attribute__((aligned(16))) char smem[];
    volatile LDSAS unsigned* st = (volatile LDSAS unsigned*)(smem + SMEM_BYTES - 16);
    XcdBarrier xb;
    if (COOP) {
        if (threadIdx.x == 0) { st[0] = 0u; st[1] = 0u; }
        __syncthreads();
        xb = xcd_barrier_post((unsigned*)(p.ws + WS_CTRL), st);
    }
    for (int ph = ph_lo; ph < ph_hi; ++ph) {
        run_phase(p, ph, smem);
        if (COOP) {
            if (REPEAT_KIND >= 0 && REPEAT_KIND < 7 && phase_kind(ph) == REPEAT_KIND) { xcd_barrier(xb); run_phase(p, ph, smem, 1); }
            if (REPEAT_KIND >= 7 && REPEAT_KIND <= 9 && phase_kind(ph) == 3) { xcd_barrier(xb); phase_mid(p, (ph - 2) / 5, smem, (unsigned*)(p.ws + WS_CTRL) + 3584 + 16 * (ph + 12), 1 << (REPEAT_KIND - 7)); }
            if (ph + 1 < ph_hi) xcd_barrier(xb);
        }
    }
}

#ifndef N_LAUNCH_MODE
#define N_LAUNCH_MODE 1
#endif

extern "C" void kernel_launch(void* const* d_in, const int* in_sizes, int n_in, void* d_out, int out_size, void* d_ws, size_t ws_size, hipStream_t stream) {
    static int grid = 0;
    if (grid == 0) {
        int dev = 0, cus = 0, per_cu = 0;
        hipGetDevice(&dev);
        hipDeviceGetAttribute(&cus, hipDeviceAttributeMultiprocessorCount, dev);
        hipFuncSetAttribute((const void*)mega<true>, hipFuncAttributeMaxDynamicSharedMemorySize, SMEM_BYTES);
        hipFuncSetAttribute((const void*)mega<false>, hipFuncAttributeMaxDynamicSharedMemorySize, SMEM_BYTES);
        hipOccupancyMaxActiveBlocksPerMultiprocessor(&per_cu, (const void*)mega<true>, 256, SMEM_BYTES);
        if (per_cu < 1) per_cu = 1;
        if (per_cu > 2) per_cu = 2;
        grid = cus * per_cu;
        if (ws_size < WS_END) { fprintf(stderr, "workspace too small: %zu < %zu\n", ws_size, (size_t)WS_END); grid = -1; }
    }
    if (grid < 0) return;
    Params p{};
    p.x = (const float*)d_in[0]; p.c = (const float*)d_in[1]; p.w_ada = (const float*)d_in[2]; p.b_ada = (const float*)d_in[3];
    p.w_in = (const float*)d_in[4]; p.b_f = (const float*)d_in[5]; p.cmp_pe = (const float*)d_in[6]; p.cmp_w1 = (const float*)d_in[7];
    p.cmp_w2 = (const float*)d_in[8]; p.w_out = (const float*)d_in[9]; p.ln_g = (const float*)d_in[10]; p.ln_b = (const float*)d_in[11];
    p.out = (float*)d_out; p.ws = (char*)d_ws;
    (void)hipMemsetAsync((char*)d_ws + WS_CTRL, 0, 16384, stream);
#if N_LAUNCH_MODE == 1
    hipLaunchKernelGGL(mega<true>, dim3(grid), dim3(256), SMEM_BYTES, stream, p, 0, N_PHASES);
#else
    for (int ph = 0; ph < N_PHASES; ++ph) hipLaunchKernelGGL(mega<false>, dim3(grid), dim3(256), SMEM_BYTES, stream, p, ph, ph + 1);
#endif
}
```

Baseline: 1.511 ms.

## Enlarge GEMM tiles, store out-projection as bf16, split DSA indexer from attention

The shared GEMM k-loop now computes 256x128 tiles with a 3-stage LDS ring instead of 128x128 with 4 stages, halving the number of units in the input and output projections. The output projection applies the gate in registers and writes bf16 through a shared-memory staging tile, so the LayerNorm phase reads half the bytes. NSA-q rope is recomputed at flush time instead of being held in extra registers. DSA is split into a per-8-token indexer/top-k unit that writes selection bitmasks to a new global workspace, and an attention unit scheduled alongside NSA. The bf16 intermediate reduces precision and the larger tiles raise register pressure.

Result: faster. 1.396 ms (-7.6%).

```diff
diff --git a/kernel.hip b/kernel.hip
--- a/kernel.hip
+++ b/kernel.hip
@@ -17,7 +17,7 @@
 #define LDSAS __attribute__((address_space(3)))
 
 constexpr int NB = 8, S = 2048, DM = 1024, NTOK = NB * S;
-constexpr int HP = 4160, UP = 1088, WP = 1088, ZP = 1056, W1P = 2112;
+constexpr int HP = 4160, UP = 1088, WP = 1088, ZP = 1088, W1P = 2112;
 constexpr int C_DSAQ = 0, C_DSAK = 256, C_DSAV = 320, C_IDXQ = 384, C_IDXK = 640, C_MISC = 672, C_FOXQ = 704, C_FOXK = 1088, C_FOXV = 1472,
               C_NSAQ = 1856, C_KC = 2240, C_VC = 2368, C_KS = 2496, C_VS = 2624, C_KW = 2752, C_VW = 2880, C_GATE = 3008;
 constexpr float LOG2E = 1.4426950408889634f;
@@ -41,7 +41,8 @@
 constexpr size_t WS_KC = WS_LOGF + (size_t)8 * 6 * 2048 * 4;
 constexpr size_t WS_VC = WS_KC + (size_t)8 * 2 * 128 * 64 * 2;
 constexpr size_t WS_H = WS_VC + (size_t)8 * 2 * 128 * 64 * 2;
-constexpr size_t WS_END = WS_H + (size_t)NTOK * HP * 2;
+constexpr size_t WS_BM = WS_H + (size_t)NTOK * HP * 2;
+constexpr size_t WS_END = WS_BM + (size_t)NTOK * 64 * 4;
 static_assert(WS_END <= (size_t)256 * 1024 * 1024, "workspace");
 
 constexpr int SMEM_BYTES = 78848;
@@ -185,97 +186,96 @@
 }
 
 constexpr int KP = 72, CTP = 132;
-DEV void gemm_kloop(const bf16_t* __restrict__ X, int ldx, const bf16_t* __restrict__ W, int ldw, int K, int m0, int n0, char* smem, f32x16 (&acc)[2][2], int tid) {
+constexpr int GST = 24576;
+DEV void gemm_kloop(const bf16_t* __restrict__ X, int ldx, const bf16_t* __restrict__ W, int ldw, int K, int m0, int n0, char* smem, f32x16 (&acc)[2][4], int tid) {
     const int lane = tid & 63, w = __builtin_amdgcn_readfirstlane(tid >> 6), wm = w >> 1, wn = w & 1, r32 = lane & 31, h = lane >> 5;
-    const bf16_t* xg[2]; const bf16_t* wg[2];
-#pragma unroll
-    for (int i = 0; i < 2; ++i) { const int row = 16 * (2 * w + i) + (lane >> 2), kc = (lane & 3) ^ ((row >> 2) & 3);
-        xg[i] = X + (size_t)(m0 + row) * ldx + kc * 8; wg[i] = W + (size_t)(n0 + row) * ldw + kc * 8; }
-#define GEMM_STAGE(kt) do { const int st_ = ((kt) & 3) * 16384; _Pragma("unroll") for (int i = 0; i < 2; ++i) { \
-        __builtin_amdgcn_global_load_lds((const unsigned*)(xg[i] + (kt) * 32), (LDSAS unsigned*)(smem + st_ + (2 * w + i) * 1024), 16, 0, 0); \
-        __builtin_amdgcn_global_load_lds((const unsigned*)(wg[i] + (kt) * 32), (LDSAS unsigned*)(smem + st_ + 8192 + (2 * w + i) * 1024), 16, 0, 0); } } while (0)
+    const bf16_t* xg[4]; const bf16_t* wg[2];
+#pragma unroll
+    for (int i = 0; i < 4; ++i) { const int row = 16 * (4 * w + i) + (lane >> 2), kc = (lane & 3) ^ ((row >> 2) & 3); xg[i] = X + (size_t)(m0 + row) * ldx + kc * 8; }
+#pragma unroll
+    for (int i = 0; i < 2; ++i) { const int row = 16 * (2 * w + i) + (lane >> 2), kc = (lane & 3) ^ ((row >> 2) & 3); wg[i] = W + (size_t)(n0 + row) * ldw + kc * 8; }
+#define GEMM_STAGE(kt, stb) do { \
+        _Pragma("unroll") for (int i = 0; i < 4; ++i) __builtin_amdgcn_global_load_lds((const unsigned*)(xg[i] + (kt) * 32), (LDSAS unsigned*)(smem + (stb) + (4 * w + i) * 1024), 16, 0, 0); \
+        _Pragma("unroll") for (int i = 0; i < 2; ++i) __builtin_amdgcn_global_load_lds((const unsigned*)(wg[i] + (kt) * 32), (LDSAS unsigned*)(smem + (stb) + 16384 + (2 * w + i) * 1024), 16, 0, 0); } while (0)
 #pragma unroll
     for (int i = 0; i < 2; ++i)
 #pragma unroll
-        for (int j = 0; j < 2; ++j)
+        for (int j = 0; j < 4; ++j)
 #pragma unroll
             for (int r = 0; r < 16; ++r) acc[i][j][r] = 0.f;
     const int nk = K / 32;
-    int offA[2], offB[2];
-#pragma unroll
-    for (int i = 0; i < 2; ++i) { const int ra = wm * 64 + 32 * i + r32, rb = wn * 64 + 32 * i + r32;
-        offA[i] = 8192 + ra * 64 + ((h ^ ((ra >> 2) & 3)) << 4); offB[i] = rb * 64 + ((h ^ ((rb >> 2) & 3)) << 4); }
-    GEMM_STAGE(0); GEMM_STAGE(1); GEMM_STAGE(2);
+    int offA[2], offB[4];
+#pragma unroll
+    for (int i = 0; i < 2; ++i) { const int ra = wm * 64 + 32 * i + r32; offA[i] = 16384 + ra * 64 + ((h ^ ((ra >> 2) & 3)) << 4); }
+#pragma unroll
+    for (int j = 0; j < 4; ++j) { const int rb = wn * 128 + 32 * j + r32; offB[j] = rb * 64 + ((h ^ ((rb >> 2) & 3)) << 4); }
+    GEMM_STAGE(0, 0); GEMM_STAGE(1, GST);
+    int cur = 0, nxt = 2 * GST;
     for (int kt = 0; kt < nk; ++kt) {
-        if (kt + 2 < nk) asm volatile("s_waitcnt vmcnt(8)" ::: "memory");
-        else if (kt + 1 < nk) asm volatile("s_waitcnt vmcnt(4)" ::: "memory");
+        if (kt + 1 < nk) asm volatile("s_waitcnt vmcnt(6)" ::: "memory");
         else asm volatile("s_waitcnt vmcnt(0)" ::: "memory");
         __builtin_amdgcn_s_barrier();
         asm volatile("" ::: "memory");
-        if (kt + 3 < nk) GEMM_STAGE(kt + 3);
-        const char* st = smem + (kt & 3) * 16384;
+        if (kt + 2 < nk) GEMM_STAGE(kt + 2, nxt);
+        const char* st = smem + cur;
 #pragma unroll
         for (int s2 = 0; s2 < 2; ++s2) {
-            bf16x8 a[2], b[2];
-#pragma unroll
-            for (int i = 0; i < 2; ++i) { a[i] = *(const bf16x8*)(st + (offA[i] ^ (s2 << 5))); b[i] = *(const bf16x8*)(st + (offB[i] ^ (s2 << 5))); }
+            bf16x8 a[2], b[4];
+#pragma unroll
+            for (int i = 0; i < 2; ++i) a[i] = *(const bf16x8*)(st + (offA[i] ^ (s2 << 5)));
+#pragma unroll
+            for (int j = 0; j < 4; ++j) b[j] = *(const bf16x8*)(st + (offB[j] ^ (s2 << 5)));
 #pragma unroll
             for (int i = 0; i < 2; ++i)
 #pragma unroll
-                for (int j = 0; j < 2; ++j) acc[i][j] = mfma(a[i], b[j], acc[i][j]);
-        }
+                for (int j = 0; j < 4; ++j) acc[i][j] = mfma(a[i], b[j], acc[i][j]);
+        }
+        nxt = cur; cur = cur == 2 * GST ? 0 : cur + GST;
     }
 #undef GEMM_STAGE
-    __syncthreads();
-}
-DEV void acc_to_ct(const f32x16 (&acc)[2][2], char* smem, int tid) {
-    const int lane = tid & 63, w = __builtin_amdgcn_readfirstlane(tid >> 6), wm = w >> 1, wn = w & 1, r32 = lane & 31, h = lane >> 5;
-    float* Ct = (float*)smem;
-#pragma unroll
-    for (int i = 0; i < 2; ++i)
-#pragma unroll
-        for (int j = 0; j < 2; ++j)
-#pragma unroll
-            for (int a = 0; a < 4; ++a) {
-                f32x4 v = {acc[i][j][4 * a], acc[i][j][4 * a + 1], acc[i][j][4 * a + 2], acc[i][j][4 * a + 3]};
-                *(f32x4*)(Ct + (wn * 64 + 32 * j + r32) * CTP + wm * 64 + 32 * i + 8 * a + 4 * h) = v;
-            }
     __syncthreads();
 }
 
 constexpr int CSP = 136;
 DEV float silu_fast(float a) { return a * __builtin_amdgcn_rcpf(1.0f + fexp2(-LOG2E * a)); }
 DEV void cs_store4(bf16_t* Cs, int row, int col, float a, float b, float c, float d) { u32x2 v; v.x = cvt_pk(a, b); v.y = cvt_pk(c, d); *(u32x2*)(Cs + row * CSP + col) = v; }
+DEV void cs_flush(const bf16_t* Cs, bf16_t* dst, size_t ldd, int tid) {
+#pragma unroll
+    for (int it = 0; it < 16; ++it) { const int row = (tid >> 4) + 16 * it, ch = tid & 15;
+        *(u32x4*)(dst + (size_t)row * ldd + ch * 8) = *(const u32x4*)(Cs + row * CSP + ch * 8); }
+}
 DEV void phase_gemm_in(const Params& p, int L, char* smem) {
     const bf16_t* U = (const bf16_t*)(p.ws + WS_U);
     const bf16_t* W = (const bf16_t*)(p.ws + WS_WINT) + (size_t)L * 4096 * WP;
     bf16_t* H = (bf16_t*)(p.ws + WS_H);
     bf16_t* Cs = (bf16_t*)smem;
-    for (int u = blockIdx.x; u < 4096; u += gridDim.x) {
+    for (int u = blockIdx.x; u < 2048; u += gridDim.x) {
         int tid_ = threadIdx.x; OPAQUE_V(tid_); const int tid = tid_;
         const int lane = tid & 63, w = __builtin_amdgcn_readfirstlane(tid >> 6), wm = w >> 1, wn = w & 1, r32 = lane & 31, h = lane >> 5;
-        const int mt = u >> 5, nt = u & 31, m0 = mt * 128, c64 = 2 * nt + wm;
-        f32x16 acc[2][2];
+        const int mt = u >> 5, nt = u & 31, m0 = mt * 256, c64 = 2 * nt + wm;
+        f32x16 acc[2][4];
         gemm_kloop(U, UP, W, WP, 1024, m0, nt * 128, smem, acc, tid);
         const bool is_rope64 = c64 <= 4 || (c64 >= 29 && c64 <= 34) || c64 == 39 || c64 == 40 || c64 == 43 || c64 == 44;
         const bool is_nsaq = c64 >= 29 && c64 <= 34;
-        f32x16 rot0[2], rot1[2];
-#pragma unroll
-        for (int j = 0; j < 2; ++j) {
-            const int trow = 64 * wn + 32 * j + r32, token = m0 + trow, pos = token & 2047;
+#pragma unroll
+        for (int j = 0; j < 4; ++j) {
+            const int trow = 128 * wn + 32 * j + r32, token = m0 + trow, pos = token & 2047;
             f32x16& A0 = acc[0][j]; f32x16& A1 = acc[1][j];
             if (is_rope64) {
-                const float sc = (c64 <= 3 || is_nsaq) ? QS : 1.0f;
-                const f32x2* ct = (const f32x2*)(p.ws + WS_CS64) + pos * 32 + 4 * h;
-#pragma unroll
-                for (int a = 0; a < 4; ++a) {
-                    const f32x4 c01 = *(const f32x4*)(ct + 8 * a), c23 = *(const f32x4*)(ct + 8 * a + 2);
-                    const float cs_[4] = {c01[0], c01[2], c23[0], c23[2]}, sn_[4] = {c01[1], c01[3], c23[1], c23[3]};
-#pragma unroll
-                    for (int k = 0; k < 4; ++k) { const float x1 = A0[4 * a + k], x2 = A1[4 * a + k];
-                        const float o1 = (x1 * cs_[k] - x2 * sn_[k]) * sc, o2 = (x1 * sn_[k] + x2 * cs_[k]) * sc;
-                        if (is_nsaq) { rot0[j][4 * a + k] = o1; rot1[j][4 * a + k] = o2; A0[4 * a + k] = x1 * sc; A1[4 * a + k] = x2 * sc; }
-                        else { A0[4 * a + k] = o1; A1[4 * a + k] = o2; } }
+                if (is_nsaq) {
+#pragma unroll
+                    for (int r = 0; r < 16; ++r) { A0[r] *= QS; A1[r] *= QS; }
+                } else {
+                    const float sc = c64 <= 3 ? QS : 1.0f;
+                    const f32x2* ct = (const f32x2*)(p.ws + WS_CS64) + pos * 32 + 4 * h;
+#pragma unroll
+                    for (int a = 0; a < 4; ++a) {
+                        const f32x4 c01 = *(const f32x4*)(ct + 8 * a), c23 = *(const f32x4*)(ct + 8 * a + 2);
+                        const float cs_[4] = {c01[0], c01[2], c23[0], c23[2]}, sn_[4] = {c01[1], c01[3], c23[1], c23[3]};
+#pragma unroll
+                        for (int k = 0; k < 4; ++k) { const float x1 = A0[4 * a + k], x2 = A1[4 * a + k];
+                            A0[4 * a + k] = (x1 * cs_[k] - x2 * sn_[k]) * sc; A1[4 * a + k] = (x1 * sn_[k] + x2 * cs_[k]) * sc; }
+                    }
                 }
             } else if ((c64 >= 6 && c64 <= 10)) {
                 const f32x2* ct = (const f32x2*)(p.ws + WS_CS32) + pos * 16 + 4 * h;
@@ -321,24 +321,29 @@
             }
         }
         __syncthreads();
-#pragma unroll
-        for (int it = 0; it < 8; ++it) { const int row = (tid >> 4) + 16 * it, ch = tid & 15;
-            *(u32x4*)(H + (size_t)(m0 + row) * HP + nt * 128 + ch * 8) = *(const u32x4*)(Cs + row * CSP + ch * 8); }
+        cs_flush(Cs, H + (size_t)m0 * HP + nt * 128, HP, tid);
         if (nt >= 14 && nt <= 17) {
             __syncthreads();
             if (is_nsaq) {
 #pragma unroll
-                for (int j = 0; j < 2; ++j) { const int trow = 64 * wn + 32 * j + r32;
+                for (int j = 0; j < 4; ++j) { const int trow = 128 * wn + 32 * j + r32, pos = (m0 + trow) & 2047;
+                    const f32x16& A0 = acc[0][j]; const f32x16& A1 = acc[1][j];
+                    const f32x2* ct = (const f32x2*)(p.ws + WS_CS64) + pos * 32 + 4 * h;
 #pragma unroll
                     for (int a = 0; a < 4; ++a) {
-                        cs_store4(Cs, trow, 64 * wm + 8 * a + 4 * h, rot0[j][4 * a], rot0[j][4 * a + 1], rot0[j][4 * a + 2], rot0[j][4 * a + 3]);
-                        cs_store4(Cs, trow, 64 * wm + 32 + 8 * a + 4 * h, rot1[j][4 * a], rot1[j][4 * a + 1], rot1[j][4 * a + 2], rot1[j][4 * a + 3]);
+                        const f32x4 c01 = *(const f32x4*)(ct + 8 * a), c23 = *(const f32x4*)(ct + 8 * a + 2);
+                        const float cs_[4] = {c01[0], c01[2], c23[0], c23[2]}, sn_[4] = {c01[1], c01[3], c23[1], c23[3]};
+                        float o1[4], o2[4];
+#pragma unroll
+                        for (int k = 0; k < 4; ++k) { const float x1 = A0[4 * a + k], x2 = A1[4 * a + k]; o1[k] = x1 * cs_[k] - x2 * sn_[k]; o2[k] = x1 * sn_[k] + x2 * cs_[k]; }
+                        cs_store4(Cs, trow, 64 * wm + 8 * a + 4 * h, o1[0], o1[1], o1[2], o1[3]);
+                        cs_store4(Cs, trow, 64 * wm + 32 + 8 * a + 4 * h, o2[0], o2[1], o2[2], o2[3]);
                     } }
             }
             __syncthreads();
             bf16_t* QR = (bf16_t*)(p.ws + WS_QROT);
 #pragma unroll
-            for (int it = 0; it < 8; ++it) { const int row = (tid >> 4) + 16 * it, ch = tid & 15; const int cc = 2 * nt + (ch >> 3);
+            for (int it = 0; it < 16; ++it) { const int row = (tid >> 4) + 16 * it, ch = tid & 15; const int cc = 2 * nt + (ch >> 3);
                 if (cc >= 29 && cc <= 34) *(u32x4*)(QR + (size_t)(m0 + row) * 384 + (cc - 29) * 64 + (ch & 7) * 8) = *(const u32x4*)(Cs + row * CSP + ch * 8); }
         }
         __syncthreads();
@@ -347,28 +352,34 @@
 DEV void phase_out(const Params& p, int L, char* smem) {
     const bf16_t* A = (const bf16_t*)(p.ws + WS_MIX);
     const bf16_t* W = (const bf16_t*)(p.ws + WS_WOUTT) + (size_t)L * 1024 * WP;
-    float* Z = (float*)(p.ws + WS_H);
+    bf16_t* Z = (bf16_t*)(p.ws + WS_H);
     const float* mod = (const float*)(p.ws + WS_MOD) + (size_t)L * 8 * 3072;
-    for (int u = blockIdx.x; u < 1024; u += gridDim.x) {
-        const int mt = u >> 3, nt = u & 7, m0 = mt * 128, n0 = nt * 128;
-        int tx_ = threadIdx.x; OPAQUE_V(tx_);
-        { f32x16 acc[2][2]; gemm_kloop(A, UP, W, WP, 1024, m0, n0, smem, acc, tx_); acc_to_ct(acc, smem, tx_); }
-        const float* Ct = (const float*)smem;
-#pragma unroll
-        for (int i = 0; i < 16; ++i) {
-            const int item = tx_ + 256 * i, row = item >> 5, c4 = (item & 31) * 4, token = m0 + row, b = token >> 11;
-            const f32x4 y = *(const f32x4*)(Ct + row * CTP + c4);
-            const f32x4 g = *(const f32x4*)(mod + (size_t)b * 3072 + 2048 + n0 + c4);
-            f32x4 z;
-#pragma unroll
-            for (int k = 0; k < 4; ++k) z[k] = (1.0f + g[k]) * y[k];
-            *(f32x4*)(Z + (size_t)token * ZP + n0 + c4) = z;
+    bf16_t* Cs = (bf16_t*)smem;
+    for (int u = blockIdx.x; u < 512; u += gridDim.x) {
+        int tid_ = threadIdx.x; OPAQUE_V(tid_); const int tid = tid_;
+        const int lane = tid & 63, w = __builtin_amdgcn_readfirstlane(tid >> 6), wm = w >> 1, wn = w & 1, r32 = lane & 31, h = lane >> 5;
+        const int mt = u >> 3, nt = u & 7, m0 = mt * 256, n0 = nt * 128, b = m0 >> 11;
+        f32x16 acc[2][4];
+        gemm_kloop(A, UP, W, WP, 1024, m0, n0, smem, acc, tid);
+        f32x4 g1[2][4];
+#pragma unroll
+        for (int i = 0; i < 2; ++i)
+#pragma unroll
+            for (int a = 0; a < 4; ++a) g1[i][a] = *(const f32x4*)(mod + (size_t)b * 3072 + 2048 + n0 + 64 * wm + 32 * i + 8 * a + 4 * h) + 1.0f;
+#pragma unroll
+        for (int j = 0; j < 4; ++j) { const int trow = 128 * wn + 32 * j + r32;
+#pragma unroll
+            for (int i = 0; i < 2; ++i)
+#pragma unroll
+                for (int a = 0; a < 4; ++a) cs_store4(Cs, trow, 64 * wm + 32 * i + 8 * a + 4 * h, acc[i][j][4 * a] * g1[i][a][0], acc[i][j][4 * a + 1] * g1[i][a][1], acc[i][j][4 * a + 2] * g1[i][a][2], acc[i][j][4 * a + 3] * g1[i][a][3]);
         }
         __syncthreads();
+        cs_flush(Cs, Z + (size_t)m0 * ZP + n0, ZP, tid);
+        __syncthreads();
     }
 }
 DEV void phase_ln(const Params& p, int L) {
-    const float* Z = (const float*)(p.ws + WS_H);
+    const bf16_t* Z = (const bf16_t*)(p.ws + WS_H);
     const float* xin = L == 0 ? p.x : p.out;
     const float* mod = (const float*)(p.ws + WS_MOD) + (size_t)8 * 3072;
     bf16_t* U = (bf16_t*)(p.ws + WS_U);
@@ -380,7 +391,8 @@
             f32x4 v[4]; float s = 0.f;
 #pragma unroll
             for (int i = 0; i < 4; ++i) { const f32x4 xv = *(const f32x4*)(xin + (size_t)row * 1024 + 256 * i + 4 * lane);
-                v[i] = *(const f32x4*)(Z + (size_t)row * ZP + 256 * i + 4 * lane) + ALPHA * xv; s += (v[i][0] + v[i][1]) + (v[i][2] + v[i][3]); }
+                const u32x2 zz = *(const u32x2*)(Z + (size_t)row * ZP + 256 * i + 4 * lane);
+                v[i] = (f32x4){bf_lo(zz.x), bf_hi(zz.x), bf_lo(zz.y), bf_hi(zz.y)} + ALPHA * xv; s += (v[i][0] + v[i][1]) + (v[i][2] + v[i][3]); }
 #pragma unroll
             for (int o = 32; o >= 1; o >>= 1) s += __shfl_xor(s, o);
             const float mean = s * (1.0f / 1024.0f); float q = 0.f;
@@ -625,8 +637,8 @@
 }
 
 constexpr int BMP = 65;
-#ifndef DSA_REP_TOPK
-#define DSA_REP_TOPK 1
+#ifndef DSA_PROBE_STG
+#define DSA_PROBE_STG 0
 #endif
 #ifndef DSA_REP_IDX
 #define DSA_REP_IDX 1
@@ -634,6 +646,7 @@
 DEV unsigned ford(float f) { const unsigned u = __float_as_uint(f); return u ^ ((u >> 31) ? 0xffffffffu : 0x80000000u); }
 constexpr int TK_NB = 256;
 DEV unsigned funord(unsigned k) { return k ^ ((k >> 31) ? 0x80000000u : 0xffffffffu); }
+template <int STG>
 DEV void topk_row(const float* sc, int n, unsigned* bmrow, unsigned* hist  , int lane) {
     const int nch = (n + 63) >> 6;
     if (n <= 256) {
@@ -652,6 +665,7 @@
     }
 #pragma unroll
     for (int o = 32; o >= 1; o >>= 1) { vmax = fmaxf(vmax, __shfl_xor(vmax, o)); vmin = fminf(vmin, __shfl_xor(vmin, o)); }
+    if (STG <= 1) { if (lane == 0) bmrow[0] = __float_as_uint(vmax + vmin); return; }
     float Tf; bool tiecut = false; int need_eq = 0;
     if (!(vmax > vmin)) { Tf = vmax; tiecut = true; }
     else {
@@ -664,6 +678,7 @@
         for (int i = 0; i < 32; ++i) { bn[i] = TK_NB - 1;
             if (i < nch) { int b = (int)((vmax - v[i]) * scale); b = b > TK_NB - 1 ? TK_NB - 1 : b; bn[i] = b; atomicAdd(&hist[b], 1u); } }
         __builtin_amdgcn_wave_barrier();
+        if (STG <= 2) { if (lane == 0) bmrow[0] = hist[3] + bn[7]; return; }
         unsigned hb[4]; unsigned sl = 0u;
 #pragma unroll
         for (int q = 0; q < 4; ++q) { hb[q] = hist[4 * lane + q]; sl += hb[q]; }
@@ -680,6 +695,7 @@
         const int need = 256 - (int)abv;
         const unsigned cntb = hist[bstar];
         __builtin_amdgcn_wave_barrier();
+        if (STG <= 3) { if (lane == 0) bmrow[0] = cntb + need; return; }
         unsigned T;
         if (cntb > (unsigned)TK_NB) {
             T = 0u;
@@ -720,6 +736,7 @@
         }
         Tf = __uint_as_float(funord(T));
     }
+    if (STG <= 4) { if (lane == 0) bmrow[0] = __float_as_uint(Tf) + (tiecut ? 1 : 0); return; }
     if (!tiecut) {
 #pragma unroll
         for (int i = 0; i < 32; ++i) { unsigned long long sm = 0ull; if (i < nch) sm = __ballot(v[i] >= Tf);
@@ -744,17 +761,15 @@
         }
     }
 }
-DEV void dsa_unit(const Params& p, int b, int qb, char* smem) {
+DEV void dsa_index_unit(const Params& p, int b, int sb8, char* smem) {
     float* sc = (float*)smem;
-    unsigned* bm = (unsigned*)(smem + 65536);
-    unsigned* hist = (unsigned*)(smem + 65536 + 32 * BMP * 4) + __builtin_amdgcn_readfirstlane(threadIdx.x >> 6) * TK_NB;
-    char* ksm = smem; char* vsm = smem + KT_BYTES;
+    unsigned* hist = (unsigned*)(smem + 65536) + __builtin_amdgcn_readfirstlane(threadIdx.x >> 6) * TK_NB;
     int tid_ = threadIdx.x; OPAQUE_V(tid_); const int tid = tid_, lane = tid & 63, w = __builtin_amdgcn_readfirstlane(tid >> 6), r32 = lane & 31, h = lane >> 5;
-    const int t0 = qb * 32;
     const bf16_t* H = (const bf16_t*)(p.ws + WS_H) + (size_t)b * S * HP;
     const float* IW = (const float*)(p.ws + WS_IW) + (size_t)b * S * 8;
-    for (int sb = 0; sb < 4; ++sb) {
-        const int ts = t0 + 8 * sb, nkeys = ts + 8, nkt = ((nkeys + 63) >> 6) << 1;
+    unsigned* BM = (unsigned*)(p.ws + WS_BM) + (size_t)b * S * 64;
+    {
+        const int ts = 8 * sb8, nkeys = ts + 8, nkt = ((nkeys + 63) >> 6) << 1;
         const int tl = 2 * ((r32 >> 2) & 1) + (r32 >> 4), head = ((r32 >> 3) & 1) * 4 + (r32 & 3);
         bf16x8 af[2][2]; f32x4 wv[2][4];
 #pragma unroll
@@ -764,8 +779,6 @@
 #pragma unroll
             for (int a = 0; a < 4; ++a) wv[mt][a] = *(const f32x4*)(IW + (size_t)(ts + 4 * mt + 2 * h + (a >> 1)) * 8 + (a & 1) * 4);
         }
-#pragma unroll 1
-        for (int rep_ = 0; rep_ < DSA_REP_IDX; ++rep_) {
         bf16x8 bfn[2];
         if (w < nkt) {
 #pragma unroll
@@ -792,11 +805,22 @@
                 sc[(rowA + 1) * 2048 + key] = key <= tokA + 1 ? sB + 0.0f : NEG_INF;
             }
         }
-        }
         __syncthreads();
 #pragma unroll 1
-        for (int rr = 0; rr < 2 * DSA_REP_TOPK; ++rr) { const int row = 2 * w + (rr & 1); topk_row(sc + row * 2048, ts + row + 1, bm + (8 * sb + row) * BMP, hist, lane); }
+        for (int rr = 0; rr < 2; ++rr) { const int row = 2 * w + rr; topk_row<9>(sc + row * 2048, ts + row + 1, BM + (size_t)(ts + row) * 64, hist, lane); }
         __syncthreads();
+    }
+}
+DEV void dsa_attn_unit(const Params& p, int b, int qb, char* smem) {
+    char* ksm = smem; char* vsm = smem + KT_BYTES;
+    unsigned* bm = (unsigned*)(smem + KT_BYTES + VT_BYTES);
+    int tid_ = threadIdx.x; OPAQUE_V(tid_); const int tid = tid_, lane = tid & 63, w = __builtin_amdgcn_readfirstlane(tid >> 6), r32 = lane & 31, h = lane >> 5;
+    const int t0 = qb * 32;
+    const bf16_t* H = (const bf16_t*)(p.ws + WS_H) + (size_t)b * S * HP;
+    {
+        const unsigned* BM = (const unsigned*)(p.ws + WS_BM) + ((size_t)b * S + t0) * 64;
+#pragma unroll
+        for (int i = 0; i < 8; ++i) { const int e = tid + 256 * i; bm[(e >> 6) * BMP + (e & 63)] = BM[e]; }
     }
     const int tq = t0 + r32;
     bf16x8 qf[4]; load_qf(H + (size_t)tq * HP + C_DSAQ + 64 * w, h, qf);
@@ -1112,26 +1136,25 @@
     return (int)st[2];
 }
 DEV void phase_mid(const Params& p, int L, char* smem, unsigned* ctr, int tmask = 7) {
-    constexpr int N_CMP = 128, N_TOT = 128 + 512 + 768;
+    constexpr int N_CMP = 128, N_FOX = 768, N_IDX = 2048;
     for (;;) {
         const int u = grab_unit(ctr, smem);
-        if (u >= N_TOT) break;
+        if (u >= N_CMP + N_FOX + N_IDX) break;
         int v = u;
-        if (v < 256) { const int qb = 63 - (v >> 3), b = v & 7; if (tmask & 1) dsa_unit(p, b, qb, smem); continue; }
-        v -= 256;
         if (v < N_CMP) { const int kv = v & 1, g = (v >> 1) & 1, cc = (v >> 2) & 3, b = v >> 4; if (tmask & 4) cmp_unit(p, L, kv, b, g, cc, smem); continue; }
         v -= N_CMP;
-        const int sI = 15 - (v >> 6), r = v & 63;
-        if (r < 48) { if (tmask & 2) fox_unit(p, r / 6, r % 6, sI, smem); }
-        else { const int r2 = r - 48, qb = 2 * sI + 1 - (r2 >> 3), b = r2 & 7; if (tmask & 1) dsa_unit(p, b, qb, smem); }
+        if (v < N_FOX) { const int qb = 15 - v / 48, r = v % 48; if (tmask & 2) fox_unit(p, r / 6, r % 6, qb, smem); continue; }
+        v -= N_FOX;
+        { const int sb8 = 255 - (v >> 3), b = v & 7; if (tmask & 1) dsa_index_unit(p, b, sb8, smem); }
     }
 }
 DEV void phase_nsa(const Params& p, char* smem, unsigned* ctr) {
     for (;;) {
         const int u = grab_unit(ctr, smem);
-        if (u >= 768) break;
-        const int qb = 15 - u / 48, r = u % 48, b = r / 6, g = (r % 6) / 3, j = r % 3;
-        nsa_unit(p, b, g, qb, j, smem);
+        if (u >= 768 + 512) break;
+        const int sI = 15 - u / 80, r = u % 80;
+        if (r < 48) { const int b = r / 6, g = (r % 6) / 3, j = r % 3; nsa_unit(p, b, g, sI, j, smem); }
+        else { const int r2 = r - 48, qb = 4 * sI + 3 - (r2 >> 3), b = r2 & 7; dsa_attn_unit(p, b, qb, smem); }
     }
 }
 #ifndef PHASE_MASK
```
